# Kernel optimization log

Hardware: AMD Instinct MI355X
Metric: run time of the kernel (lower is better)

## Reference

```python
"""Hybrid decoder trunk: DEPTH post-norm (DeepNorm) layers, each with parallel head groups.

Per layer i (x is the residual stream, already layer-normalised):
  x <- LN(alpha*x + 0.5*SwiGLU_1(x))                      macaron first half-step FFN
  x <- LN(alpha*x + W_out [NSA | DiffAttn | FoX](x W_in))   parallel head groups, concatenated
  x <- LN(alpha*x + 0.5*SwiGLU_2(x))                      macaron second half-step FFN
  x <- x + sigmoid(x W_g + b_g) * (p[i] W_p)              per-layer input embedding
Inputs: x (BATCH, SEQ, D_MODEL) f32, p (DEPTH, BATCH, SEQ, PLE_DIM) f32, stacked per-layer weights.
Output: (BATCH, SEQ, D_MODEL).
"""
import math
import jax, jax.numpy as jnp
from jax import lax
import numpy as np

D_MODEL = 1024
BATCH = 32
SEQ = 2048
DEPTH = 2

HEAD_DIM = 64
NSA_HEADS = 4
DIFF_HEADS = 4
FOX_HEADS = 8
NSA_WIDTH = NSA_HEADS * HEAD_DIM
DIFF_WIDTH = DIFF_HEADS * HEAD_DIM
FOX_WIDTH = FOX_HEADS * HEAD_DIM
MIX_WIDTH = NSA_WIDTH + DIFF_WIDTH + FOX_WIDTH
NSA_KV_HEADS = 1
NSA_GROUP = NSA_HEADS // NSA_KV_HEADS
NSA_BRANCHES = 3
CMP_BLOCK = 32
CMP_STRIDE = 16
CMP_HIDDEN = 256
SLC_BLOCK = 64
SLC_TOPK = 16
WINDOW = 512
DIFF_QK_DIM = HEAD_DIM // 2
DIFF_V_DIM = HEAD_DIM
D_FF = 2752
PLE_DIM = 256
ROPE_THETA = 10000.0
QUERY_BLOCK = 128
SLC_QUERY_BLOCK = 32
LN_EPS = 1e-5
NEG_BIG = -1e30
DEEPNORM_ALPHA = (2.0 * DEPTH) ** 0.25
DEEPNORM_BETA = (8.0 * DEPTH) ** -0.25
IN_SPLITS = (
    NSA_WIDTH,
    6 * NSA_KV_HEADS * HEAD_DIM,
    NSA_BRANCHES * NSA_HEADS,
    2 * DIFF_HEADS * DIFF_QK_DIM,
    2 * DIFF_HEADS * DIFF_QK_DIM,
    DIFF_HEADS * DIFF_V_DIM,
    FOX_WIDTH, FOX_WIDTH, FOX_WIDTH,
    FOX_HEADS,
)
IN_COLS = sum(IN_SPLITS)


def layer_norm(x, g, b):
    xf = x.astype(jnp.float32)
    mu = jnp.mean(xf, axis=-1, keepdims=True)
    var = jnp.mean(jnp.square(xf - mu), axis=-1, keepdims=True)
    return ((xf - mu) * lax.rsqrt(var + LN_EPS) * g.astype(jnp.float32) + b.astype(jnp.float32)).astype(x.dtype)


def rope(x, pos):
    d = x.shape[-1]
    inv = ROPE_THETA ** (-jnp.arange(0, d, 2, dtype=jnp.float32) / d)
    ang = pos.astype(jnp.float32)[:, None] * inv[None, :]
    cos = jnp.cos(ang)[:, None, :]
    sin = jnp.sin(ang)[:, None, :]
    xf = x.astype(jnp.float32)
    x1, x2 = xf[..., : d // 2], xf[..., d // 2:]
    return jnp.concatenate([x1 * cos - x2 * sin, x2 * cos + x1 * sin], axis=-1).astype(x.dtype)


def swiglu(x, w_gate, w_up, w_down):
    return (jax.nn.silu(x @ w_gate) * (x @ w_up)) @ w_down


def masked_softmax(s, mask):
    p = jax.nn.softmax(jnp.where(mask, s.astype(jnp.float32), NEG_BIG), axis=-1)
    return jnp.where(mask, p, 0.0)


def sweep(fn, n_blocks):
    out = jnp.moveaxis(lax.map(fn, jnp.arange(n_blocks)), 0, 1)
    return out.reshape((out.shape[0], -1) + out.shape[3:])


def cmp_to_slc_matrix(n_cmp, n_slc):
    c0 = np.arange(n_cmp) * CMP_STRIDE
    s0 = np.arange(n_slc) * SLC_BLOCK
    m = (c0[:, None] < s0[None, :] + SLC_BLOCK) & (c0[:, None] + CMP_BLOCK > s0[None, :])
    return jnp.asarray(m.astype(np.float32))


def nsa_attention(q, k_cmp, v_cmp, k_slc, v_slc, k_win, v_win, gates, pos_k, pos_v, phi_k1, phi_k2, phi_v1, phi_v2):
    B, S = q.shape[0], q.shape[1]
    scale = HEAD_DIM ** -0.5
    t = jnp.arange(S)
    n_cmp = (S - CMP_BLOCK) // CMP_STRIDE + 1
    starts = jnp.arange(n_cmp) * CMP_STRIDE
    idx = starts[:, None] + jnp.arange(CMP_BLOCK)[None, :]

    def compress(kv, pe, w1, w2):
        blk = kv[:, idx] + pe[:, None, :]
        blk = jnp.transpose(blk, (0, 1, 3, 2, 4)).reshape(B, n_cmp, NSA_KV_HEADS, CMP_BLOCK * HEAD_DIM)
        return jax.nn.gelu(blk @ w1) @ w2

    block_end = starts + CMP_BLOCK - 1
    kc = rope(compress(k_cmp, pos_k, phi_k1, phi_k2), block_end)
    vc = compress(v_cmp, pos_v, phi_v1, phi_v2)
    mask_c = block_end[None, :] <= t[:, None]
    s_c = jnp.einsum('bthgd,bchd->bhgtc', q, kc) * scale
    p_c = masked_softmax(s_c, mask_c)
    o_cmp = jnp.einsum('bhgtc,bchd->bthgd', p_c.astype(vc.dtype), vc)
    n_slc = S // SLC_BLOCK
    top = min(SLC_TOPK, n_slc)
    imp = jnp.sum(p_c, axis=2) @ cmp_to_slc_matrix(n_cmp, n_slc)
    j = jnp.arange(n_slc)[None, :]
    blk_t = (t // SLC_BLOCK)[:, None]
    forced = (j == 0) | (j == blk_t) | (j == blk_t - 1)
    valid = j * SLC_BLOCK <= t[:, None]
    score = jnp.where(forced, 1e9, jnp.where(valid, imp, -1.0))
    _, sel = lax.top_k(score, top)
    sel = jnp.transpose(sel, (0, 2, 1, 3))
    k_blk = jnp.transpose(k_slc.reshape(B, n_slc, SLC_BLOCK, NSA_KV_HEADS, HEAD_DIM), (0, 3, 1, 2, 4))
    v_blk = jnp.transpose(v_slc.reshape(B, n_slc, SLC_BLOCK, NSA_KV_HEADS, HEAD_DIM), (0, 3, 1, 2, 4))
    b_idx = jnp.arange(B)[:, None, None, None]
    h_idx = jnp.arange(NSA_KV_HEADS)[None, None, :, None]

    def slc_block(i):
        t0 = i * SLC_QUERY_BLOCK
        qb = lax.dynamic_slice_in_dim(q, t0, SLC_QUERY_BLOCK, axis=1)
        sb = lax.dynamic_slice_in_dim(sel, t0, SLC_QUERY_BLOCK, axis=1)
        kg = k_blk[b_idx, h_idx, sb]
        vg = v_blk[b_idx, h_idx, sb].reshape(B, SLC_QUERY_BLOCK, NSA_KV_HEADS, top * SLC_BLOCK, HEAD_DIM)
        key_pos = sb[..., None] * SLC_BLOCK + jnp.arange(SLC_BLOCK)
        tq = t0 + jnp.arange(SLC_QUERY_BLOCK)
        mask = (key_pos <= tq[None, :, None, None, None]).reshape(B, SLC_QUERY_BLOCK, NSA_KV_HEADS, 1, top * SLC_BLOCK)
        s = jnp.einsum('bqhgd,bqhkld->bqhgkl', qb, kg) * scale
        p = masked_softmax(s.reshape(B, SLC_QUERY_BLOCK, NSA_KV_HEADS, NSA_GROUP, top * SLC_BLOCK), mask)
        return jnp.einsum('bqhgn,bqhnd->bqhgd', p.astype(vg.dtype), vg)

    o_slc = sweep(slc_block, S // SLC_QUERY_BLOCK)
    k_pad = jnp.pad(k_win, ((0, 0), (WINDOW, 0), (0, 0), (0, 0)))
    v_pad = jnp.pad(v_win, ((0, 0), (WINDOW, 0), (0, 0), (0, 0)))

    def win_block(i):
        t0 = i * QUERY_BLOCK
        qb = lax.dynamic_slice_in_dim(q, t0, QUERY_BLOCK, axis=1)
        kb = lax.dynamic_slice_in_dim(k_pad, t0, WINDOW + QUERY_BLOCK, axis=1)
        vb = lax.dynamic_slice_in_dim(v_pad, t0, WINDOW + QUERY_BLOCK, axis=1)
        key_pos = t0 - WINDOW + jnp.arange(WINDOW + QUERY_BLOCK)
        tq = (t0 + jnp.arange(QUERY_BLOCK))[:, None]
        mask = (key_pos[None, :] <= tq) & (key_pos[None, :] > tq - WINDOW) & (key_pos[None, :] >= 0)
        s = jnp.einsum('bqhgd,bkhd->bhgqk', qb, kb) * scale
        p = masked_softmax(s, mask)
        return jnp.einsum('bhgqk,bkhd->bqhgd', p.astype(vb.dtype), vb)

    o_win = sweep(win_block, S // QUERY_BLOCK)
    out = gates[..., 0:1] * o_cmp + gates[..., 1:2] * o_slc + gates[..., 2:3] * o_win
    return out.reshape(B, S, NSA_WIDTH)


def diff_attention(q, k, v, lam_params, subln_g, lambda_init):
    B, S = q.shape[0], q.shape[1]
    lp = lam_params.astype(jnp.float32)
    lam = jnp.exp(jnp.sum(lp[0] * lp[1])) - jnp.exp(jnp.sum(lp[2] * lp[3])) + lambda_init
    scale = DIFF_QK_DIM ** -0.5
    kpos = jnp.arange(S)

    def block(i):
        t0 = i * QUERY_BLOCK
        qb = lax.dynamic_slice_in_dim(q, t0, QUERY_BLOCK, axis=1)
        mask = kpos[None, :] <= (t0 + jnp.arange(QUERY_BLOCK))[:, None]
        s = jnp.einsum('bqhcd,bkhcd->bhcqk', qb, k) * scale
        p = masked_softmax(s, mask)
        a = p[:, :, 0] - lam * p[:, :, 1]
        return jnp.einsum('bhqk,bkhd->bqhd', a.astype(v.dtype), v)

    o = sweep(block, S // QUERY_BLOCK).astype(jnp.float32)
    o = o * lax.rsqrt(jnp.mean(jnp.square(o), axis=-1, keepdims=True) + LN_EPS) * subln_g.astype(jnp.float32)
    o = o * (1.0 - lambda_init)
    return o.astype(v.dtype).reshape(B, S, DIFF_WIDTH)


def forgetting_attention(q, k, v, f_logit):
    B, S = q.shape[0], q.shape[1]
    c = jnp.cumsum(jax.nn.log_sigmoid(f_logit.astype(jnp.float32)), axis=1)
    cT = jnp.transpose(c, (0, 2, 1))
    scale = HEAD_DIM ** -0.5
    kpos = jnp.arange(S)

    def block(i):
        t0 = i * QUERY_BLOCK
        qb = lax.dynamic_slice_in_dim(q, t0, QUERY_BLOCK, axis=1)
        cq = lax.dynamic_slice_in_dim(cT, t0, QUERY_BLOCK, axis=2)
        mask = kpos[None, :] <= (t0 + jnp.arange(QUERY_BLOCK))[:, None]
        s = jnp.einsum('bqhd,bkhd->bhqk', qb, k).astype(jnp.float32) * scale + (cq[..., :, None] - cT[..., None, :])
        p = masked_softmax(s, mask)
        return jnp.einsum('bhqk,bkhd->bqhd', p.astype(v.dtype), v)

    return sweep(block, S // QUERY_BLOCK).reshape(B, S, FOX_WIDTH)


def hybrid_mixer(x, w_in, fox_b_f, nsa_pos_k, nsa_pos_v, nsa_phi_k1, nsa_phi_k2, nsa_phi_v1, nsa_phi_v2,
                 diff_lambda, diff_subln_g, w_out, lambda_init):
    B, S, _ = x.shape
    pos = jnp.arange(S, dtype=jnp.int32)
    proj = x @ w_in
    offsets = np.cumsum(IN_SPLITS)[:-1].tolist()
    nsa_q, nsa_kv, nsa_g, diff_q, diff_k, diff_v, fox_q, fox_k, fox_v, fox_f = jnp.split(proj, offsets, axis=-1)
    q = rope(nsa_q.reshape(B, S, NSA_HEADS, HEAD_DIM), pos).reshape(B, S, NSA_KV_HEADS, NSA_GROUP, HEAD_DIM)
    kv = nsa_kv.reshape(B, S, 6, NSA_KV_HEADS, HEAD_DIM)
    gates = jax.nn.sigmoid(nsa_g.reshape(B, S, NSA_KV_HEADS, NSA_GROUP, NSA_BRANCHES))
    o_nsa = nsa_attention(q, kv[:, :, 0], kv[:, :, 1], rope(kv[:, :, 2], pos), kv[:, :, 3],
                          rope(kv[:, :, 4], pos), kv[:, :, 5], gates,
                          nsa_pos_k, nsa_pos_v, nsa_phi_k1, nsa_phi_k2, nsa_phi_v1, nsa_phi_v2)
    dq = rope(diff_q.reshape(B, S, 2 * DIFF_HEADS, DIFF_QK_DIM), pos).reshape(B, S, DIFF_HEADS, 2, DIFF_QK_DIM)
    dk = rope(diff_k.reshape(B, S, 2 * DIFF_HEADS, DIFF_QK_DIM), pos).reshape(B, S, DIFF_HEADS, 2, DIFF_QK_DIM)
    o_diff = diff_attention(dq, dk, diff_v.reshape(B, S, DIFF_HEADS, DIFF_V_DIM), diff_lambda, diff_subln_g, lambda_init)
    o_fox = forgetting_attention(fox_q.reshape(B, S, FOX_HEADS, HEAD_DIM), fox_k.reshape(B, S, FOX_HEADS, HEAD_DIM),
                                 fox_v.reshape(B, S, FOX_HEADS, HEAD_DIM), fox_f + fox_b_f)
    return jnp.concatenate([o_nsa, o_diff, o_fox], axis=-1) @ w_out


def setup_inputs(seed: int = 0) -> dict:
    key = jax.random.key(seed)
    ks = iter(jax.random.split(key, 32))
    L = DEPTH

    def nrm(shape, scale):
        return jax.random.normal(next(ks), shape, jnp.float32) * scale

    return {
        "x": nrm((BATCH, SEQ, D_MODEL), 1.0),
        "p": nrm((DEPTH, BATCH, SEQ, PLE_DIM), 1.0),
        "ln_g": 1.0 + nrm((L, 3, D_MODEL), 0.01),
        "ln_b": nrm((L, 3, D_MODEL), 0.01),
        "ffn1_w_gate": nrm((L, D_MODEL, D_FF), D_MODEL ** -0.5),
        "ffn1_w_up": nrm((L, D_MODEL, D_FF), D_MODEL ** -0.5),
        "ffn1_w_down": nrm((L, D_FF, D_MODEL), DEEPNORM_BETA * D_FF ** -0.5),
        "ffn2_w_gate": nrm((L, D_MODEL, D_FF), D_MODEL ** -0.5),
        "ffn2_w_up": nrm((L, D_MODEL, D_FF), D_MODEL ** -0.5),
        "ffn2_w_down": nrm((L, D_FF, D_MODEL), DEEPNORM_BETA * D_FF ** -0.5),
        "w_in": nrm((L, D_MODEL, IN_COLS), D_MODEL ** -0.5),
        "fox_b_f": 2.0 + nrm((L, FOX_HEADS), 0.1),
        "nsa_pos_k": nrm((L, CMP_BLOCK, HEAD_DIM), 0.02),
        "nsa_pos_v": nrm((L, CMP_BLOCK, HEAD_DIM), 0.02),
        "nsa_phi_k1": nrm((L, CMP_BLOCK * HEAD_DIM, CMP_HIDDEN), (CMP_BLOCK * HEAD_DIM) ** -0.5),
        "nsa_phi_k2": nrm((L, CMP_HIDDEN, HEAD_DIM), CMP_HIDDEN ** -0.5),
        "nsa_phi_v1": nrm((L, CMP_BLOCK * HEAD_DIM, CMP_HIDDEN), (CMP_BLOCK * HEAD_DIM) ** -0.5),
        "nsa_phi_v2": nrm((L, CMP_HIDDEN, HEAD_DIM), CMP_HIDDEN ** -0.5),
        "diff_lambda": nrm((L, 4, DIFF_QK_DIM), 0.1),
        "diff_subln_g": 1.0 + nrm((L, DIFF_V_DIM), 0.01),
        "w_out": nrm((L, MIX_WIDTH, D_MODEL), DEEPNORM_BETA * MIX_WIDTH ** -0.5),
        "ple_w_gate": nrm((L, D_MODEL, D_MODEL), D_MODEL ** -0.5),
        "ple_b_gate": nrm((L, D_MODEL), 0.01),
        "ple_w_proj": nrm((L, PLE_DIM, D_MODEL), PLE_DIM ** -0.5),
    }


def reference(x, p, ln_g, ln_b, ffn1_w_gate, ffn1_w_up, ffn1_w_down, ffn2_w_gate, ffn2_w_up, ffn2_w_down,
              w_in, fox_b_f, nsa_pos_k, nsa_pos_v, nsa_phi_k1, nsa_phi_k2, nsa_phi_v1, nsa_phi_v2,
              diff_lambda, diff_subln_g, w_out, ple_w_gate, ple_b_gate, ple_w_proj):
    for i in range(DEPTH):
        lambda_init = 0.8 - 0.6 * math.exp(-0.3 * i)
        h = 0.5 * swiglu(x, ffn1_w_gate[i], ffn1_w_up[i], ffn1_w_down[i])
        x = layer_norm(DEEPNORM_ALPHA * x + h, ln_g[i, 0], ln_b[i, 0])
        h = hybrid_mixer(x, w_in[i], fox_b_f[i], nsa_pos_k[i], nsa_pos_v[i], nsa_phi_k1[i], nsa_phi_k2[i],
                         nsa_phi_v1[i], nsa_phi_v2[i], diff_lambda[i], diff_subln_g[i], w_out[i], lambda_init)
        x = layer_norm(DEEPNORM_ALPHA * x + h, ln_g[i, 1], ln_b[i, 1])
        h = 0.5 * swiglu(x, ffn2_w_gate[i], ffn2_w_up[i], ffn2_w_down[i])
        x = layer_norm(DEEPNORM_ALPHA * x + h, ln_g[i, 2], ln_b[i, 2])
        x = x + jax.nn.sigmoid(x @ ple_w_gate[i] + ple_b_gate[i]) * (p[i] @ ple_w_proj[i])
    return x
```

## Files before the change

### kernel.hip

```cpp
#include <hip/hip_runtime.h>
#include <hip/hip_cooperative_groups.h>
#include <cstdio>
#include <cstdint>
#include <cmath>
namespace cg = cooperative_groups;

constexpr size_t K_WS_BIG = (size_t)484 << 20, K_WS_TBL = (size_t)1 << 20, K_TB_COS64 = 0, K_TB_SIN64 = 256 * 1024, K_TB_COS32 = 512 * 1024, K_TB_SIN32 = 640 * 1024;

namespace pg8 {
#define PG8_LAS __attribute__((address_space(3)))
typedef unsigned short bf16_t;
typedef short bf16x8 __attribute__((ext_vector_type(8)));
typedef float f32x4 __attribute__((ext_vector_type(4)));
typedef unsigned u32x4 __attribute__((ext_vector_type(4)));
constexpr int BM = 256, BK = 64, HALF = 128, HTB = HALF * BK * 2  , STAGE_BYTES = 8 * HTB, NXCD = 8, WGM = 8;

__host__ __device__ __forceinline__ int lds_byte(int r, int c) { const int st = (r >> 4) * 2 + (c >> 5), rr = r & 15, cc = c & 31, ob = rr * 64 + cc * 2; return st * 1024 + (ob ^ (((ob >> 9) & 1) << 5)); }
__host__ __device__ __forceinline__ void stage_rc(int b, int& R, int& C) { const int st = b / 1024, sb = b % 1024, swz = sb ^ (((sb >> 9) & 1) << 5); R = (st >> 1) * 16 + swz / 64; C = (st & 1) * 32 + (swz % 64) / 2; }
__host__ __device__ __forceinline__ int perm32(int rho) { const int n = rho >> 4, i = rho & 15; return 8 * (i >> 2) + 4 * n + (i & 3); }

struct Unit { int pm, pn; };
struct Gemm { const bf16_t* A; const bf16_t* Bt; int M, N, K; };

struct StaticOrder {
    int nM, nN, nwg, G, c;
    __host__ __device__ void init(int M, int N, int G_, int c_) { nM = M / BM; nN = N / BM; nwg = nM * nN; G = G_; c = c_; }
    __host__ __device__ bool next(int i, Unit& u) const {
        const long L = (long)i * G + c; if (L >= nwg) return false;
        int wgid = (int)L; { const int q = nwg / NXCD, r = nwg % NXCD, xcd = wgid % NXCD, off = wgid / NXCD; wgid = (xcd < r ? xcd * (q + 1) : r * (q + 1) + (xcd - r) * q) + off; }
        const int nig = WGM * nN, gid = wgid / nig, fm = gid * WGM, gsz = (nM - fm) < WGM ? (nM - fm) : WGM;
        u.pm = fm + ((wgid % nig) % gsz); u.pn = (wgid % nig) / gsz; return true;
    }
    __device__ __forceinline__ void a_ready(const Unit&) const {}
    __device__ __forceinline__ void done(const Unit&) const {}
};

__device__ __forceinline__ unsigned cvt_pk_bf16(float lo, float hi) { unsigned r; asm volatile("v_cvt_pk_bf16_f32 %0, %1, %2" : "=v"(r) : "v"(lo), "v"(hi)); return r; }
typedef unsigned u32x2 __attribute__((ext_vector_type(2)));
typedef float f32x2 __attribute__((ext_vector_type(2)));
struct EpiBf16 {
    static constexpr bool PERM = true, AFTER_DRAIN = false;
    bf16_t* O; int ldc;
    __device__ __forceinline__ void operator()(const f32x4 (&acc)[2][2][4][2], const Unit& u, int wr, int wc, int fr, int fq) const {
        const int row0 = u.pm * BM + wr * 64 + fr; const int col0 = u.pn * BM + wc * 32 + 8 * fq;
#pragma unroll
        for (int ai = 0; ai < 2; ++ai)
#pragma unroll
            for (int m = 0; m < 4; ++m) { bf16_t* rowp = O + (size_t)(row0 + ai * HALF + m * 16) * ldc + col0;
#pragma unroll
                for (int bj = 0; bj < 2; ++bj) { const f32x4 v0 = acc[ai][bj][m][0], v1 = acc[ai][bj][m][1];
                    u32x4 w; w.x = cvt_pk_bf16(v0[0], v0[1]); w.y = cvt_pk_bf16(v0[2], v0[3]); w.z = cvt_pk_bf16(v1[0], v1[1]); w.w = cvt_pk_bf16(v1[2], v1[3]);
                    *(u32x4*)(rowp + bj * HALF) = w; } __builtin_amdgcn_sched_barrier(0); }
    }
};
__device__ __forceinline__ int proj_seg_type(int s) { return (s < 4 || s == 6 || s == 8) ? 1 : ((s >= 10 && s < 18) ? 2 : 0); }
struct EpiProjRope {
    static constexpr bool PERM = true, AFTER_DRAIN = false;
    unsigned char* ws; int ldc;
    __device__ __forceinline__ void operator()(const f32x4 (&acc)[2][2][4][2], const Unit& u, int wr, int wc, int fr, int fq) const {
        asm volatile("" : "+v"(fr), "+v"(fq));
        unsigned char* w_ = ws; asm volatile("" : "+s"(w_));
        bf16_t* O = (bf16_t*)(w_ + ::K_WS_BIG); const float* cos64 = (const float*)(w_ + ::K_WS_TBL + ::K_TB_COS64); const float* sin64 = (const float*)(w_ + ::K_WS_TBL + ::K_TB_SIN64);
        const float* cos32 = (const float*)(w_ + ::K_WS_TBL + ::K_TB_COS32); const float* sin32 = (const float*)(w_ + ::K_WS_TBL + ::K_TB_SIN32);
        const int s = u.pn * 4 + wc, ty = proj_seg_type(s);
        const int row0 = u.pm * BM + wr * 64 + fr;
        const int d0 = (ty == 2) ? 64 * s + 32 * (fq >> 1) + 8 * (fq & 1) : 64 * s + 8 * fq;
        const int dstep = (ty == 2) ? 16 : 32;
        const float* ct = (ty == 2) ? cos32 : cos64; const float* st = (ty == 2) ? sin32 : sin64;
        const int tw = (ty == 2) ? 16 : 32, i0 = (ty == 2) ? 8 * (fq & 1) : 8 * fq;
#pragma unroll
        for (int ai = 0; ai < 2; ++ai)
#pragma unroll
            for (int m = 0; m < 4; ++m) { const int row = row0 + ai * HALF + m * 16; bf16_t* rowp = O + (size_t)row * ldc + d0; const int pos = row & 2047;
#pragma unroll
                for (int n = 0; n < 2; ++n) { f32x4 x1 = acc[ai][0][m][n], x2 = acc[ai][1][m][n];
                    if (ty != 0) { const f32x4 cv = *(const f32x4*)(ct + pos * tw + i0 + 4 * n), sv = *(const f32x4*)(st + pos * tw + i0 + 4 * n);
                        const f32x4 y1 = x1 * cv - x2 * sv, y2 = x2 * cv + x1 * sv; x1 = y1; x2 = y2; }
                    u32x2 w; w.x = cvt_pk_bf16(x1[0], x1[1]); w.y = cvt_pk_bf16(x1[2], x1[3]); *(u32x2*)(rowp + 4 * n) = w;
                    w.x = cvt_pk_bf16(x2[0], x2[1]); w.y = cvt_pk_bf16(x2[2], x2[3]); *(u32x2*)(rowp + dstep + 4 * n) = w;
                    __builtin_amdgcn_sched_barrier(0); } }
    }
};
__device__ __forceinline__ float silu_mul(float g, float uu) { return g * uu * __builtin_amdgcn_rcpf(1.0f + __builtin_amdgcn_exp2f(-1.44269504f * g)); }
struct EpiSwiGLU {
    static constexpr bool PERM = true, AFTER_DRAIN = false;
    bf16_t* H; int ldh;
    __device__ __forceinline__ void operator()(const f32x4 (&acc)[2][2][4][2], const Unit& u, int wr, int wc, int fr, int fq) const {
        const int row0 = u.pm * BM + wr * 64 + fr; const int col0 = u.pn * HALF + wc * 32 + 8 * fq;
#pragma unroll
        for (int ai = 0; ai < 2; ++ai)
#pragma unroll
            for (int m = 0; m < 4; ++m) { bf16_t* rowp = H + (size_t)(row0 + ai * HALF + m * 16) * ldh + col0;
                const f32x4 g0 = acc[ai][0][m][0], g1 = acc[ai][0][m][1], u0 = acc[ai][1][m][0], u1 = acc[ai][1][m][1];
                u32x4 w; w.x = cvt_pk_bf16(silu_mul(g0[0], u0[0]), silu_mul(g0[1], u0[1])); w.y = cvt_pk_bf16(silu_mul(g0[2], u0[2]), silu_mul(g0[3], u0[3]));
                w.z = cvt_pk_bf16(silu_mul(g1[0], u1[0]), silu_mul(g1[1], u1[1])); w.w = cvt_pk_bf16(silu_mul(g1[2], u1[2]), silu_mul(g1[3], u1[3]));
                *(u32x4*)rowp = w; __builtin_amdgcn_sched_barrier(0); }
    }
};
struct EpiResid {
    static constexpr bool PERM = false, AFTER_DRAIN = false;
    const float* X; float* Y; float alpha, s; const bf16_t* XBs; const float* g; const float* b;
    const float* ST_unused = nullptr;
    __device__ __forceinline__ void operator()(const f32x4 (&acc)[2][2][4][2], const Unit& u, int wr, int wc, int fr, int fq) const {
        const int col0 = u.pn * BM + wc * 32 + 4 * fq;
#pragma unroll
        for (int ai = 0; ai < 2; ++ai)
#pragma unroll
            for (int m = 0; m < 4; ++m) { const int row = u.pm * BM + ai * HALF + wr * 64 + m * 16 + fr; const size_t off = (size_t)row * 1024 + col0;
#pragma unroll
                for (int bj = 0; bj < 2; ++bj)
#pragma unroll
                    for (int n = 0; n < 2; ++n) { f32x4 xv;
                        if (XBs) { const u32x2 pw = *(const u32x2*)(XBs + off + bj * HALF + n * 16); xv[0] = __uint_as_float(pw.x << 16); xv[1] = __uint_as_float(pw.x & 0xffff0000u); xv[2] = __uint_as_float(pw.y << 16); xv[3] = __uint_as_float(pw.y & 0xffff0000u); }
                        else xv = *(const f32x4*)(X + off + bj * HALF + n * 16);
                        *(f32x4*)(Y + off + bj * HALF + n * 16) = xv * alpha + acc[ai][bj][m][n] * s; } }
    }
};
struct EpiPle {
    static constexpr bool PERM = false, AFTER_DRAIN = false;
    const bf16_t* XBs; float* OUT; bf16_t* XB; const float* bias; const bf16_t* PP;
    __device__ __forceinline__ void operator()(const f32x4 (&acc)[2][2][4][2], const Unit& u, int wr, int wc, int fr, int fq) const {
        const int col0 = u.pn * BM + wc * 32 + 4 * fq;
#pragma unroll
        for (int ai = 0; ai < 2; ++ai)
#pragma unroll
            for (int m = 0; m < 4; ++m) { const int row = u.pm * BM + ai * HALF + wr * 64 + m * 16 + fr; const size_t off = (size_t)row * 1024 + col0;
#pragma unroll
                for (int bj = 0; bj < 2; ++bj)
#pragma unroll
                    for (int n = 0; n < 2; ++n) { const int co = bj * HALF + n * 16;
                        f32x4 xv; { const u32x2 xw = *(const u32x2*)(XBs + off + co); xv[0] = __uint_as_float(xw.x << 16); xv[1] = __uint_as_float(xw.x & 0xffff0000u); xv[2] = __uint_as_float(xw.y << 16); xv[3] = __uint_as_float(xw.y & 0xffff0000u); }
                        const f32x4 bv = *(const f32x4*)(bias + col0 + co);
                        const u32x2 pw = *(const u32x2*)(PP + off + co);
                        f32x4 pv; pv[0] = __uint_as_float(pw.x << 16); pv[1] = __uint_as_float(pw.x & 0xffff0000u); pv[2] = __uint_as_float(pw.y << 16); pv[3] = __uint_as_float(pw.y & 0xffff0000u);
                        f32x4 o;
#pragma unroll
                        for (int e = 0; e < 4; ++e) { const float z = acc[ai][bj][m][n][e] + bv[e]; const float sg = __builtin_amdgcn_rcpf(1.0f + __builtin_amdgcn_exp2f(-1.44269504f * z)); o[e] = xv[e] + sg * pv[e]; }
                        *(f32x4*)(OUT + off + co) = o;
                        if (XB) { u32x2 w; w.x = cvt_pk_bf16(o[0], o[1]); w.y = cvt_pk_bf16(o[2], o[3]); *(u32x2*)(XB + off + co) = w; } } }
    }
};
template <class Epi, class Sched, bool ALIGN_EPI = false, bool SP2 = false>
__device__ __forceinline__ void gemm_phase(PG8_LAS unsigned char* lds, const Gemm g, const Sched& S, const Epi& E, const int tid_in) {
    int tid_ = tid_in; asm volatile("" : "+v"(tid_));
    const int tid = tid_, wid = __builtin_amdgcn_readfirstlane(tid >> 6), lane = tid & 63, wr = wid >> 2, wc = wid & 3, fr = lane & 15, fq = lane >> 4;
    const int K = g.K, nt = K / BK;
    unsigned voffA[2], voffB[2];
#pragma unroll
    for (int i = 0; i < 2; ++i) { int R, C; stage_rc(tid * 16 + i * 8192, R, C); const int Rb = Epi::PERM ? ((R & ~31) + perm32(R & 31)) : R;
        voffA[i] = (unsigned)(R * K + C) * 2u; voffB[i] = (unsigned)(Rb * K + C) * 2u; }
    const size_t kstep = (size_t)(BK * 2);
    const size_t hstep = (size_t)HALF * K * 2;
    const size_t tstep = 2 * hstep;
    const unsigned ldsw = (unsigned)wid * 1024u;
    const int aoff = lds_byte(wr * 64 + fr, fq * 8), boff = lds_byte(wc * 32 + fr, fq * 8);
#define PG8_SA(b, h) (((b) * 2 + (h)) * HTB)
#define PG8_SB(b, h) ((4 + (b) * 2 + (h)) * HTB)
#define PG8_STAGE(bufoff, gbase, voff) do { _Pragma("unroll") for (int _i = 0; _i < 2; ++_i) \
        __builtin_amdgcn_global_load_lds((const unsigned*)((const char*)(gbase) + (voff)[_i]), (PG8_LAS unsigned*)(lds + (bufoff) + ldsw + _i * 8192), 16, 0, 0); } while (0)
#define PG8_LDA(dst, b, h) do { _Pragma("unroll") for (int m = 0; m < 4; ++m) _Pragma("unroll") for (int k = 0; k < 2; ++k) dst[m][k] = *(const PG8_LAS bf16x8*)(lds + PG8_SA(b, h) + aoff + m * 2048 + k * 1024); } while (0)
#define PG8_LDB(dst, b, h) do { _Pragma("unroll") for (int n = 0; n < 2; ++n) _Pragma("unroll") for (int k = 0; k < 2; ++k) dst[n][k] = *(const PG8_LAS bf16x8*)(lds + PG8_SB(b, h) + boff + n * 2048 + k * 1024); } while (0)
#define PG8_MMA(ai, bj, At, Bt) do { __builtin_amdgcn_s_setprio(1); _Pragma("unroll") for (int m = 0; m < 4; ++m) _Pragma("unroll") for (int n = 0; n < 2; ++n) _Pragma("unroll") for (int k = 0; k < 2; ++k) \
        acc[ai][bj][m][n] = __builtin_amdgcn_mfma_f32_16x16x32_bf16(Bt[n][k], At[m][k], acc[ai][bj][m][n], 0, 0, 0); __builtin_amdgcn_s_setprio(0); } while (0)
#define PG8_WAIT_V(n) asm volatile("s_waitcnt vmcnt(" #n ")" ::: "memory")
#define PG8_WAIT_L(n) asm volatile("s_waitcnt lgkmcnt(" #n ")" ::: "memory")
#define PG8_BAR __builtin_amdgcn_s_barrier()
#define PG8_SCHED __builtin_amdgcn_sched_barrier(0)
    Unit cur, nxt; int ui = 0;
    if (!S.next(0, cur)) return;
    f32x4 acc[2][2][4][2];
#pragma unroll
    for (int a = 0; a < 2; ++a)
#pragma unroll
        for (int b = 0; b < 2; ++b)
#pragma unroll
            for (int m = 0; m < 4; ++m)
#pragma unroll
                for (int n = 0; n < 2; ++n) acc[a][b][m][n] = (f32x4){0.f, 0.f, 0.f, 0.f};
    bf16x8 At[4][2], B0[2][2], B1[2][2];
    const char* cA = (const char*)g.A + (size_t)cur.pm * tstep; const char* cB = (const char*)g.Bt + (size_t)cur.pn * tstep;
    S.a_ready(cur);
    if constexpr (SP2) {
        PG8_STAGE(PG8_SB(0, 0), cB, voffB); PG8_STAGE(PG8_SB(0, 1), cB + hstep, voffB); PG8_STAGE(PG8_SA(0, 0), cA, voffA); PG8_STAGE(PG8_SA(0, 1), cA + hstep, voffA);
        if (wr == 1) PG8_BAR;
        PG8_WAIT_V(2); PG8_BAR;
        PG8_STAGE(PG8_SB(1, 0), cB + kstep, voffB); PG8_STAGE(PG8_SA(1, 0), cA + kstep, voffA); PG8_STAGE(PG8_SB(1, 1), cB + hstep + kstep, voffB);
        PG8_WAIT_V(6); PG8_BAR;
    } else {
        PG8_STAGE(PG8_SB(0, 0), cB, voffB); PG8_STAGE(PG8_SA(0, 0), cA, voffA); PG8_STAGE(PG8_SB(0, 1), cB + hstep, voffB); PG8_STAGE(PG8_SA(0, 1), cA + hstep, voffA);
        if (wr == 1) PG8_BAR;
        PG8_WAIT_V(4); PG8_BAR;
        PG8_STAGE(PG8_SB(1, 0), cB + kstep, voffB); PG8_STAGE(PG8_SA(1, 0), cA + kstep, voffA); PG8_STAGE(PG8_SB(1, 1), cB + hstep + kstep, voffB);
        PG8_WAIT_V(6); PG8_BAR;
    }
    for (;;) {
        const bool has_next = S.next(ui + 1, nxt);
        const char* nA = has_next ? (const char*)g.A + (size_t)nxt.pm * tstep : cA; const char* nB = has_next ? (const char*)g.Bt + (size_t)nxt.pn * tstep : cB;
        for (int t = 0; t < nt; t += 2) {
            const bool last = (t == nt - 2);
            const char* a1 = cA + (size_t)(t + 1) * kstep;
            const char* a2 = last ? nA : cA + (size_t)(t + 2) * kstep; const char* b2 = last ? nB : cB + (size_t)(t + 2) * kstep;
            const char* a3 = a2 + kstep; const char* b3 = b2 + kstep;
            if (last && has_next) S.a_ready(nxt);
            if constexpr (SP2) {
            PG8_LDB(B0, 0, 0); PG8_LDB(B1, 0, 1); PG8_SCHED; PG8_LDA(At, 0, 0); PG8_STAGE(PG8_SA(1, 1), a1 + hstep, voffA);
            PG8_WAIT_V(8); PG8_WAIT_L(0); PG8_BAR; PG8_MMA(0, 0, At, B0); PG8_MMA(0, 1, At, B1); PG8_BAR; PG8_SCHED;
            PG8_LDA(At, 0, 1); PG8_STAGE(PG8_SB(0, 0), b2, voffB); PG8_STAGE(PG8_SB(0, 1), b2 + hstep, voffB); PG8_STAGE(PG8_SA(0, 0), a2, voffA);
            PG8_WAIT_V(8); PG8_WAIT_L(0); PG8_BAR; PG8_MMA(1, 0, At, B0); PG8_MMA(1, 1, At, B1); PG8_BAR; PG8_SCHED;
            PG8_LDB(B0, 1, 0); PG8_LDB(B1, 1, 1); PG8_SCHED; PG8_LDA(At, 1, 0); PG8_STAGE(PG8_SA(0, 1), a2 + hstep, voffA);
            PG8_WAIT_V(8); PG8_WAIT_L(0); PG8_BAR; PG8_MMA(0, 0, At, B0); PG8_MMA(0, 1, At, B1); PG8_BAR; PG8_SCHED;
            PG8_LDA(At, 1, 1); PG8_STAGE(PG8_SB(1, 0), b3, voffB); PG8_STAGE(PG8_SB(1, 1), b3 + hstep, voffB); PG8_STAGE(PG8_SA(1, 0), a3, voffA);
            PG8_WAIT_V(8); PG8_WAIT_L(0); PG8_BAR; PG8_MMA(1, 0, At, B0); PG8_MMA(1, 1, At, B1); PG8_BAR; PG8_SCHED;
            } else {
            PG8_LDB(B0, 0, 0); PG8_SCHED; PG8_LDA(At, 0, 0); PG8_STAGE(PG8_SA(1, 1), a1 + hstep, voffA);
            PG8_WAIT_L(8); PG8_BAR; PG8_WAIT_L(0); PG8_MMA(0, 0, At, B0); PG8_BAR; PG8_SCHED;
            PG8_LDB(B1, 0, 1); PG8_STAGE(PG8_SB(0, 0), b2, voffB);
            PG8_BAR; PG8_WAIT_L(0); PG8_MMA(0, 1, At, B1); PG8_BAR;
            PG8_LDA(At, 0, 1); PG8_STAGE(PG8_SA(0, 0), a2, voffA);
            PG8_BAR; PG8_WAIT_L(0); PG8_MMA(1, 0, At, B0); PG8_BAR; PG8_SCHED;
            PG8_STAGE(PG8_SB(0, 1), b2 + hstep, voffB);
            PG8_WAIT_V(6); PG8_BAR; PG8_MMA(1, 1, At, B1); PG8_BAR;
            PG8_LDB(B0, 1, 0); PG8_SCHED; PG8_LDA(At, 1, 0); PG8_STAGE(PG8_SA(0, 1), a2 + hstep, voffA);
            PG8_WAIT_L(8); PG8_BAR; PG8_WAIT_L(0); PG8_MMA(0, 0, At, B0); PG8_BAR; PG8_SCHED;
            PG8_LDB(B1, 1, 1); PG8_STAGE(PG8_SB(1, 0), b3, voffB);
            PG8_BAR; PG8_WAIT_L(0); PG8_MMA(0, 1, At, B1); PG8_BAR;
            PG8_LDA(At, 1, 1); PG8_STAGE(PG8_SA(1, 0), a3, voffA);
            PG8_BAR; PG8_WAIT_L(0); PG8_MMA(1, 0, At, B0); PG8_BAR; PG8_SCHED;
            PG8_STAGE(PG8_SB(1, 1), b3 + hstep, voffB);
            PG8_WAIT_V(6); PG8_BAR; PG8_MMA(1, 1, At, B1); PG8_BAR;
            }
        }
        if constexpr (ALIGN_EPI) { if (wr == 0) PG8_BAR; }
        if constexpr (!Epi::AFTER_DRAIN) { E(acc, cur, wr, wc, fr, fq); S.done(cur); }
        if (!has_next) break;
#pragma unroll
        for (int a = 0; a < 2; ++a)
#pragma unroll
            for (int b = 0; b < 2; ++b)
#pragma unroll
                for (int m = 0; m < 4; ++m)
#pragma unroll
                    for (int n = 0; n < 2; ++n) acc[a][b][m][n] = (f32x4){0.f, 0.f, 0.f, 0.f};
        cur = nxt; cA = nA; cB = nB; ++ui;
        if constexpr (ALIGN_EPI) { if (wr == 1) PG8_BAR; }
    }
    PG8_WAIT_V(0);
    if constexpr (!ALIGN_EPI) { if (wr == 0) PG8_BAR; }
    PG8_BAR;
    if constexpr (Epi::AFTER_DRAIN) { E.fused(acc, cur, wr, wc, fr, fq, lds, wid, lane); S.done(cur); }
#undef PG8_SA
#undef PG8_SB
#undef PG8_STAGE
#undef PG8_LDA
#undef PG8_LDB
#undef PG8_MMA
#undef PG8_WAIT_V
#undef PG8_WAIT_L
#undef PG8_BAR
#undef PG8_SCHED
}
}
#define DI __device__ __forceinline__
#define LAS __attribute__((address_space(3)))
typedef unsigned short bf16_t;
typedef short bf16x8 __attribute__((ext_vector_type(8)));
typedef short s16x4 __attribute__((ext_vector_type(4)));
typedef float f32x2 __attribute__((ext_vector_type(2)));
typedef float f32x4 __attribute__((ext_vector_type(4)));
typedef float f32x16 __attribute__((ext_vector_type(16)));
typedef unsigned u32x2 __attribute__((ext_vector_type(2)));
typedef unsigned u32x4 __attribute__((ext_vector_type(4)));
typedef __bf16 bf16x2_t __attribute__((ext_vector_type(2)));

constexpr int DM = 1024, BATCH = 32, SEQ = 2048, DEPTH = 2, MTOK = BATCH * SEQ, DFF = 2752, DFFP = 2816, NUP = 2 * DFFP, NPROJ = 3072, PLED = 256;
constexpr int IN_COLS = 2964;
constexpr int C_NQ = 0, C_NKV = 256, C_DQ = 640, C_DK = 896, C_DV = 1152, C_FQ = 1408, C_FK = 1920, C_FV = 2432, C_NG = 2944, C_FF = 2956;
constexpr float LN_EPS = 1e-5f;
constexpr float DN_ALPHA = 1.41421356237f;
constexpr float LOG2E = 1.44269504089f;

constexpr size_t MiB = 1u << 20;
constexpr size_t WS_CTL = 0;
constexpr size_t WS_TBL = 1 * MiB;
constexpr size_t TB_COS64 = 0, TB_SIN64 = 256 * 1024, TB_COS32 = 512 * 1024, TB_SIN32 = 640 * 1024, TB_CBIAS = 768 * 1024, TB_LAM = 772 * 1024;
constexpr size_t WS_KC = 2 * MiB, WS_VC = 2 * MiB + 512 * 1024;
constexpr size_t WS_SEL = 3 * MiB;
constexpr size_t WS_CKL = 4 * MiB;
constexpr size_t WS_W = 8 * MiB, W_LAYER = 46 * MiB;
constexpr size_t W_UP1 = 0, W_DN1 = 11 * MiB, W_UP2 = W_DN1 + 5632 * 1024, W_DN2 = W_UP2 + 11 * MiB, W_IN = W_DN2 + 5632 * 1024, W_OUT = W_IN + 6 * MiB,
                 W_PLEG = W_OUT + 2 * MiB, W_PLEP = W_PLEG + 2 * MiB, W_K1 = W_PLEP + 512 * 1024, W_V1 = W_K1 + 1 * MiB, W_K2 = W_V1 + 1 * MiB, W_V2 = W_K2 + 32 * 1024;
static_assert(W_V2 + 32 * 1024 <= W_LAYER, "weights fit");
constexpr size_t WS_XB = 100 * MiB;
constexpr size_t WS_PB = 228 * MiB;
constexpr size_t WS_OCMP = 292 * MiB;
constexpr size_t WS_MIX = 356 * MiB;
constexpr size_t WS_BIG = 484 * MiB;
constexpr size_t WS_END = 868 * MiB;
constexpr size_t WS_LNST = 6 * MiB;
static_assert(K_WS_BIG == WS_BIG && K_WS_TBL == WS_TBL && K_TB_COS64 == TB_COS64 && K_TB_SIN64 == TB_SIN64 && K_TB_COS32 == TB_COS32 && K_TB_SIN32 == TB_SIN32, "epilogue offsets");
constexpr int CW_QUEUE = 64;

DI unsigned pk2(float lo, float hi) { f32x2 v = {lo, hi}; return __builtin_bit_cast(unsigned, __builtin_convertvector(v, bf16x2_t)); }
DI float bf2f(bf16_t h) { return __uint_as_float((unsigned)h << 16); }
DI bf16_t f2bf(float f) { return (bf16_t)(pk2(f, 0.f) & 0xffffu); }
DI float wave_sum(float v) {
#pragma unroll
    for (int o = 1; o < 64; o <<= 1) v += __shfl_xor(v, o);
    return v;
}
DI int crow(int i, int hh) { return (i & 3) + 8 * (i >> 2) + 4 * hh; }
#define MFMA32(a, b, c) __builtin_amdgcn_mfma_f32_32x32x16_bf16((a), (b), (c), 0, 0, 0)
#define MFMA16(a, b, c) __builtin_amdgcn_mfma_f32_16x16x32_bf16((a), (b), (c), 0, 0, 0)
#define LDS_WAIT() asm volatile("s_waitcnt lgkmcnt(0)" ::: "memory")

struct Args {
    const float* in[24]; float* out; unsigned char* ws; int ph_lo, ph_hi;
};
typedef const __attribute__((address_space(4))) Args* ARGP;
struct Ctx {
    int tid, lane, wave, bid, G;
    unsigned char* ws; LAS unsigned char* lds;
};

DI void tr_item(const float* W, int ldn, int Ksrc, int srccol, bf16_t* WT, int ldk, int k0, int nrow0, LAS float* scr, int lane) {
#pragma unroll
    for (int i = 0; i < 32; ++i) { const int kk = 2 * i + (lane >> 5), k = k0 + kk; float v = 0.f; if (srccol >= 0 && k < Ksrc) v = W[(size_t)k * ldn + srccol]; scr[kk * 33 + (lane & 31)] = v; }
    LDS_WAIT();
    const int c = lane & 7;
#pragma unroll
    for (int j = 0; j < 4; ++j) { const int n = (lane >> 3) + 8 * j; const LAS float* s = scr + (8 * c) * 33 + n;
        u32x4 o; o.x = pk2(s[0 * 33], s[1 * 33]); o.y = pk2(s[2 * 33], s[3 * 33]); o.z = pk2(s[4 * 33], s[5 * 33]); o.w = pk2(s[6 * 33], s[7 * 33]);
        *(u32x4*)(WT + (size_t)(nrow0 + n) * ldk + k0 + 8 * c) = o; }
    LDS_WAIT();
}
DI int proj_col_of_row(int n) { const int tile = n >> 8, bj = (n >> 7) & 1, wc = (n >> 5) & 3, j = n & 31, sg = tile * 4 + wc;
    return (sg >= 10 && sg < 18) ? 64 * sg + 32 * (j >> 4) + 16 * bj + (j & 15) : 64 * sg + 32 * bj + j; }
DI int win_map(int n) { return n < 640 ? n : (n < 2944 ? n + 12 : (n < 2956 ? n - 2944 + 640 : (n < 2964 ? n : -1))); }

DI void prep_phase(const Ctx& C, ARGP a) {
    LAS float* scr = (LAS float*)(C.lds + C.wave * 16384);
    const int gw = C.bid * 8 + C.wave, NGW = C.G * 8, lane = C.lane;
    constexpr int I_UP = 16 * 176, I_DN = 44 * 32, I_IN = 16 * 96, I_SQ = 16 * 32, I_PP = 4 * 32, I_P1 = 32 * 8, I_P2 = 4 * 2;
    constexpr int PER_LAYER = 2 * I_UP + 2 * I_DN + I_IN + 2 * I_SQ + I_PP + 2 * I_P1 + 2 * I_P2;
    for (int it = gw; it < DEPTH * PER_LAYER; it += NGW) {
        const int L = it / PER_LAYER; int r = it % PER_LAYER;
        unsigned char* wb = C.ws + WS_W + (size_t)L * W_LAYER;
        if (r < 2 * I_UP) { const int f = r / I_UP; r %= I_UP; const int kb = r / 176, nb = r % 176; const int n = 32 * nb + (lane & 31);
            const int pn = n >> 8, bj = (n >> 7) & 1, hid = 128 * pn + (n & 127);
            const float* src = a->in[(f ? 7 : 4) + bj] + (size_t)L * DM * DFF;
            tr_item(src, DFF, DM, hid < DFF ? hid : -1, (bf16_t*)(wb + (f ? W_UP2 : W_UP1)), DM, 64 * kb, 32 * nb, scr, lane); continue; }
        r -= 2 * I_UP;
        if (r < 2 * I_DN) { const int f = r / I_DN; r %= I_DN; const int kb = r / 32, nb = r % 32;
            const float* src = a->in[f ? 9 : 6] + (size_t)L * DFF * DM;
            tr_item(src, DM, DFF, 32 * nb + (lane & 31), (bf16_t*)(wb + (f ? W_DN2 : W_DN1)), DFFP, 64 * kb, 32 * nb, scr, lane); continue; }
        r -= 2 * I_DN;
        if (r < I_IN) { const int kb = r / 96, nb = r % 96;
            tr_item(a->in[10] + (size_t)L * DM * IN_COLS, IN_COLS, DM, win_map(proj_col_of_row(32 * nb + (lane & 31))), (bf16_t*)(wb + W_IN), DM, 64 * kb, 32 * nb, scr, lane); continue; }
        r -= I_IN;
        if (r < 2 * I_SQ) { const int f = r / I_SQ; r %= I_SQ; const int kb = r / 32, nb = r % 32;
            tr_item(a->in[f ? 21 : 20] + (size_t)L * DM * DM, DM, DM, 32 * nb + (lane & 31), (bf16_t*)(wb + (f ? W_PLEG : W_OUT)), DM, 64 * kb, 32 * nb, scr, lane); continue; }
        r -= 2 * I_SQ;
        if (r < I_PP) { const int kb = r / 32, nb = r % 32;
            tr_item(a->in[23] + (size_t)L * PLED * DM, DM, PLED, 32 * nb + (lane & 31), (bf16_t*)(wb + W_PLEP), PLED, 64 * kb, 32 * nb, scr, lane); continue; }
        r -= I_PP;
        if (r < 2 * I_P1) { const int f = r / I_P1; r %= I_P1; const int kb = r / 8, nb = r % 8;
            tr_item(a->in[f ? 16 : 14] + (size_t)L * 2048 * 256, 256, 2048, 32 * nb + (lane & 31), (bf16_t*)(wb + (f ? W_V1 : W_K1)), 2048, 64 * kb, 32 * nb, scr, lane); continue; }
        r -= 2 * I_P1;
        { const int f = r / I_P2; r %= I_P2; const int kb = r / 2, nb = r % 2;
            tr_item(a->in[f ? 17 : 15] + (size_t)L * 256 * 64, 64, 256, 32 * nb + (lane & 31), (bf16_t*)(wb + (f ? W_V2 : W_K2)), 256, 64 * kb, 32 * nb, scr, lane); }
    }
    const size_t gt = (size_t)C.bid * 512 + C.tid, NT = (size_t)C.G * 512;
    { const float* x = a->in[0]; bf16_t* xb = (bf16_t*)(C.ws + WS_XB); const float* p = a->in[1]; bf16_t* pb = (bf16_t*)(C.ws + WS_PB);
      constexpr size_t NX = (size_t)MTOK * DM / 8, NP = (size_t)DEPTH * MTOK * PLED / 8;
      for (size_t i0 = gt; i0 < NX + NP; i0 += 4 * NT) { f32x4 v[4][2];
#pragma unroll
          for (int q = 0; q < 4; ++q) { size_t i = i0 + q * NT; if (i >= NX + NP) i = gt; const float* src = i < NX ? x + i * 8 : p + (i - NX) * 8; v[q][0] = *(const f32x4*)src; v[q][1] = *(const f32x4*)(src + 4); }
#pragma unroll
          for (int q = 0; q < 4; ++q) { size_t i = i0 + q * NT; if (i >= NX + NP) i = gt; bf16_t* dst = i < NX ? xb + i * 8 : pb + (i - NX) * 8;
              u32x4 o; o.x = pk2(v[q][0][0], v[q][0][1]); o.y = pk2(v[q][0][2], v[q][0][3]); o.z = pk2(v[q][1][0], v[q][1][1]); o.w = pk2(v[q][1][2], v[q][1][3]); *(u32x4*)dst = o; } } }
    { float* tb = (float*)(C.ws + WS_TBL);
      for (size_t i = gt; i < (size_t)SEQ * 48; i += NT) {
          int pos, k; float inv; const bool big = i < (size_t)SEQ * 32; size_t j;
          if (big) { j = i; pos = (int)(i >> 5); k = (int)(i & 31); inv = exp2f(-(float)k * (13.2877123795f / 32.0f)); }
          else { j = i - (size_t)SEQ * 32; pos = (int)(j >> 4); k = (int)(j & 15); inv = exp2f(-(float)k * (13.2877123795f / 16.0f)); }
          const float ang = (float)pos * inv; double rv = (double)ang * 0.15915494309189535; rv -= floor(rv); const float fr = (float)rv;
          const float cs = __builtin_amdgcn_cosf(fr), sn = __builtin_amdgcn_sinf(fr);
          if (big) { tb[TB_COS64 / 4 + j] = cs; tb[TB_SIN64 / 4 + j] = sn; } else { tb[TB_COS32 / 4 + j] = cs; tb[TB_SIN32 / 4 + j] = sn; } } }
    { float* cb = (float*)(C.ws + WS_TBL + TB_CBIAS);
      for (int o = gw; o < DEPTH * 2 * 256; o += NGW) { const int L = o >> 9, kv = (o >> 8) & 1, n = o & 255;
          const float* pe = a->in[kv ? 13 : 12] + (size_t)L * 2048; const float* w1 = a->in[kv ? 16 : 14] + (size_t)L * 2048 * 256;
          float s = 0.f; for (int k = lane; k < 2048; k += 64) s += pe[k] * w1[(size_t)k * 256 + n];
          s = wave_sum(s); if (lane == 0) cb[o] = s; } }
    if (C.bid == 0 && C.tid < DEPTH) { const int L = C.tid; const float* lp = a->in[18] + L * 128; float s1 = 0.f, s2 = 0.f;
        for (int k = 0; k < 32; ++k) { s1 += lp[k] * lp[32 + k]; s2 += lp[64 + k] * lp[96 + k]; }
        const float li = 0.8f - 0.6f * expf(-0.3f * (float)L);
        ((float*)(C.ws + WS_TBL + TB_LAM))[L] = expf(s1) - expf(s2) + li; }
}

DI void ln_phase(const Ctx& C, const float* X, bf16_t* XB, const float* g, const float* b) {
    const int gw = C.bid * 8 + C.wave, NGW = C.G * 8, lane = C.lane;
    f32x4 gv[4], bv[4];
#pragma unroll
    for (int j = 0; j < 4; ++j) { gv[j] = *(const f32x4*)(g + 4 * lane + 256 * j); bv[j] = *(const f32x4*)(b + 4 * lane + 256 * j); }
    for (int m = gw; m < MTOK; m += NGW) {
        const float* xr = X + (size_t)m * DM + 4 * lane; f32x4 v[4]; float s = 0.f;
#pragma unroll
        for (int j = 0; j < 4; ++j) { v[j] = *(const f32x4*)(xr + 256 * j); s += (v[j][0] + v[j][1]) + (v[j][2] + v[j][3]); }
        const float mean = wave_sum(s) * (1.f / DM); float s2 = 0.f;
#pragma unroll
        for (int j = 0; j < 4; ++j) { v[j] = v[j] - mean; s2 += (v[j][0] * v[j][0] + v[j][1] * v[j][1]) + (v[j][2] * v[j][2] + v[j][3] * v[j][3]); }
        const float rstd = 1.0f / sqrtf(wave_sum(s2) * (1.f / DM) + LN_EPS);
        bf16_t* xo = XB + (size_t)m * DM + 4 * lane;
#pragma unroll
        for (int j = 0; j < 4; ++j) { const f32x4 o = v[j] * rstd * gv[j] + bv[j];
            u32x2 w; w.x = pk2(o[0], o[1]); w.y = pk2(o[2], o[3]); *(u32x2*)(xo + 256 * j) = w; }
    }
}
#define XLAS __attribute__((address_space(3)))
#define XB_TMO      128
#define XB_XCNT(j)  (256  + 64 * (j))
#define XB_XSUB(j)  (1280 + 64 * (j))
#define XB_XGEN(j)  (2304 + 64 * (j))
#define XB_TOP      3328
#define XB_TOPGEN   3392
#define XCD_BAR_WORDS 3456
#define XB_SPIN_CAP (1u << 18)

__device__ __forceinline__ unsigned xb_ld(unsigned* p)              { return __hip_atomic_load(p, __ATOMIC_RELAXED, __HIP_MEMORY_SCOPE_AGENT); }
__device__ __forceinline__ unsigned xb_add(unsigned* p, unsigned v) { return __hip_atomic_fetch_add(p, v, __ATOMIC_RELAXED, __HIP_MEMORY_SCOPE_AGENT); }
__device__ __forceinline__ unsigned xb_xcc_id() { return (unsigned)__builtin_amdgcn_s_getreg((3 << 11) | 20) & 0xFu; }
#define XB_SPIN(cond, bar) do { unsigned _sp = 0; while (cond) { __builtin_amdgcn_s_sleep(1); \
    if ((++_sp & 255u) == 0u) { if (xb_ld(&(bar)[XB_TMO])) break; if (_sp > XB_SPIN_CAP) { atomicAdd(&(bar)[XB_TMO], 1u); break; } } } } while (0)

struct XcdBarrier {
    unsigned* bar; unsigned x;
    volatile XLAS unsigned* st;
};

__device__ __forceinline__ XcdBarrier xcd_barrier_post(unsigned* bar, volatile XLAS unsigned* st) {
    XcdBarrier b; b.bar = bar; b.x = xb_xcc_id(); b.st = st;
    if (threadIdx.x == 0) (void)xb_add(&bar[XB_XCNT(b.x)], 1u);
    return b;
}
__device__ __forceinline__ void xcd_barrier_complete(unsigned* bar, unsigned x, unsigned& nloc, unsigned& nx) {
    const unsigned G = gridDim.x * gridDim.y * gridDim.z;
    unsigned sum, cnt, mine, sp = 0u;
    for (;;) {
        sum = 0u; cnt = 0u; mine = 0u;
#pragma unroll
        for (unsigned j = 0; j < 16; ++j) { const unsigned c = xb_ld(&bar[XB_XCNT(j)]); sum += c; cnt += (c > 0u) ? 1u : 0u; mine = (j == x) ? c : mine; }
        if (sum == G) break;
        __builtin_amdgcn_s_sleep(1);
        if ((++sp & 255u) == 0u) { if (xb_ld(&bar[XB_TMO])) break; if (sp > XB_SPIN_CAP) { atomicAdd(&bar[XB_TMO], 1u); break; } }
    }
    nloc = mine > 0u ? mine : 1u; nx = cnt > 0u ? cnt : 1u;
}

__device__ __forceinline__ void xcd_barrier(const XcdBarrier& b) {
    asm volatile("s_waitcnt vmcnt(0)" ::: "memory");
    __syncthreads();
    if (threadIdx.x == 0) {
        unsigned* bar = b.bar;
        __builtin_amdgcn_s_waitcnt(0);
        unsigned nloc = b.st[0], nx = b.st[1];
        if (nloc == 0u) { xcd_barrier_complete(bar, b.x, nloc, nx); b.st[0] = nloc; b.st[1] = nx; }
        const unsigned old = xb_add(&bar[XB_XSUB(b.x)], 1u);
        const unsigned gen = old / nloc;
        if (old + 1u == (gen + 1u) * nloc) {
            __builtin_amdgcn_fence(__ATOMIC_RELEASE, "agent");
            asm volatile("s_waitcnt vmcnt(0)" ::: "memory");
            const unsigned og = xb_add(&bar[XB_TOP], 1u);
            const unsigned tg = og / nx;
            if (og + 1u == (tg + 1u) * nx) xb_add(&bar[XB_TOPGEN], 1u);
            else XB_SPIN(xb_ld(&bar[XB_TOPGEN]) == tg, bar);
            __builtin_amdgcn_fence(__ATOMIC_ACQUIRE, "agent");
            xb_add(&bar[XB_XGEN(b.x)], 1u);
            asm volatile("s_waitcnt vmcnt(0)" ::: "memory");
        } else {
            XB_SPIN(xb_ld(&bar[XB_XGEN(b.x)]) == gen, bar);
            __builtin_amdgcn_fence(__ATOMIC_ACQUIRE, "agent");
            asm volatile("s_waitcnt vmcnt(0)" ::: "memory");
        }
    }
    __syncthreads();
}
DI float gelu_tanh(float x) { const float z = 0.7978845608f * (x + 0.044715f * x * x * x); const float e = __builtin_amdgcn_exp2f(2.0f * LOG2E * z); return 0.5f * x * (2.0f - 2.0f * __builtin_amdgcn_rcpf(e + 1.0f)); }

DI void cmp_mlp_unit(const Ctx& C, const bf16_t* proj, int b, int cgp, int kv, const bf16_t* W1t, const bf16_t* W2t, const float* bias, bf16_t* outp, const float* cos64, const float* sin64) {
    constexpr int SP = 72, HP = 264;
    LAS bf16_t* span = (LAS bf16_t*)C.lds;
    LAS bf16_t* Hs = (LAS bf16_t*)(C.lds + 528 * SP * 2);
    LAS float* Os = (LAS float*)(C.lds + 528 * SP * 2 + 32 * HP * 2);
    const int tid = C.tid, lane = C.lane, w = C.wave, row16 = lane & 15, quad = lane >> 4;
    const int t0 = 512 * cgp;
    for (int idx = tid; idx < 528 * 8; idx += 512) { const int tr = idx >> 3, ch = idx & 7, t = t0 + tr; u32x4 v = {0u, 0u, 0u, 0u};
        if (t < SEQ) v = *(const u32x4*)(proj + (size_t)(b * SEQ + t) * NPROJ + C_NKV + kv * 64 + ch * 8);
        *(LAS u32x4*)(span + tr * SP + ch * 8) = v; }
    __syncthreads();
    f32x4 acc[2][2];
#pragma unroll
    for (int i = 0; i < 2; ++i)
#pragma unroll
        for (int j = 0; j < 2; ++j) acc[i][j] = (f32x4){0.f, 0.f, 0.f, 0.f};
    const bf16_t* wb0 = W1t + (size_t)(32 * w + row16) * 2048 + quad * 8;
#pragma unroll 4
    for (int ks = 0; ks < 64; ++ks) { const int l = ks >> 1, dq = ks & 1, k0 = l * 64 + 32 * dq;
        const bf16x8 b0 = *(const bf16x8*)(wb0 + k0), b1 = *(const bf16x8*)(wb0 + 16 * 2048 + k0);
        const bf16x8 a0 = *(const LAS bf16x8*)(span + (16 * row16 + l) * SP + 32 * dq + quad * 8);
        const bf16x8 a1 = *(const LAS bf16x8*)(span + (16 * (16 + row16) + l) * SP + 32 * dq + quad * 8);
        acc[0][0] = MFMA16(a0, b0, acc[0][0]); acc[0][1] = MFMA16(a0, b1, acc[0][1]); acc[1][0] = MFMA16(a1, b0, acc[1][0]); acc[1][1] = MFMA16(a1, b1, acc[1][1]); }
#pragma unroll
    for (int mi = 0; mi < 2; ++mi)
#pragma unroll
        for (int ni = 0; ni < 2; ++ni) { const int n = 32 * w + 16 * ni + row16; const float bs = bias[n];
#pragma unroll
            for (int j = 0; j < 4; ++j) Hs[(16 * mi + quad * 4 + j) * HP + n] = f2bf(gelu_tanh(acc[mi][ni][j] + bs)); }
    __syncthreads();
    { const int mt = w >> 2, nt = w & 3; f32x4 a2 = {0.f, 0.f, 0.f, 0.f};
#pragma unroll
      for (int ks = 0; ks < 8; ++ks) { const bf16x8 av = *(const LAS bf16x8*)(Hs + (16 * mt + row16) * HP + 32 * ks + quad * 8);
          const bf16x8 bv = *(const bf16x8*)(W2t + (size_t)(16 * nt + row16) * 256 + 32 * ks + quad * 8); a2 = MFMA16(av, bv, a2); }
#pragma unroll
      for (int j = 0; j < 4; ++j) Os[(16 * mt + quad * 4 + j) * 64 + 16 * nt + row16] = a2[j]; }
    __syncthreads();
    { const int c = tid >> 4, cglob = 32 * cgp + c; bf16_t* op = outp + (size_t)(b * 128 + cglob) * 64;
#pragma unroll
      for (int e = 0; e < 2; ++e) { const int i = (tid & 15) * 2 + e; float x1 = Os[c * 64 + i], x2 = Os[c * 64 + i + 32];
          if (cglob >= 127) { x1 = 0.f; x2 = 0.f; }
          else if (kv == 0) { const int pos = 16 * cglob + 31; const float cs = cos64[pos * 32 + i], sn = sin64[pos * 32 + i]; const float y1 = x1 * cs - x2 * sn, y2 = x2 * cs + x1 * sn; x1 = y1; x2 = y2; }
          op[i] = f2bf(x1); op[i + 32] = f2bf(x2); } }
    __syncthreads();
}

DI void attn_prep_phase(const Ctx& C, ARGP a, int L) {
    bf16_t* proj = (bf16_t*)(C.ws + WS_BIG);
    const float* tb = (const float*)(C.ws + WS_TBL);
    const float* cos64 = tb + TB_COS64 / 4; const float* sin64 = tb + TB_SIN64 / 4; const float* cos32 = tb + TB_COS32 / 4; const float* sin32 = tb + TB_SIN32 / 4;
    unsigned char* wb = C.ws + WS_W + (size_t)L * W_LAYER;
    for (int u = C.bid; u < BATCH * 4 * 2; u += C.G) { const int kv = u & 1, cgp = (u >> 1) & 3, b = u >> 3;
        cmp_mlp_unit(C, proj, b, cgp, kv, (const bf16_t*)(wb + (kv ? W_V1 : W_K1)), (const bf16_t*)(wb + (kv ? W_V2 : W_K2)),
                     (const float*)(C.ws + WS_TBL + TB_CBIAS) + (L * 2 + kv) * 256, (bf16_t*)(C.ws + (kv ? WS_VC : WS_KC)), cos64, sin64); }
    const int gw = C.bid * 8 + C.wave, NGW = C.G * 8, lane = C.lane;
    for (int u = gw; u < BATCH * 8; u += NGW) { const int b = u >> 3, h = u & 7; const float bf = a->in[11][L * 8 + h];
        float* ck = (float*)(C.ws + WS_CKL) + (size_t)u * SEQ + lane * 32; const bf16_t* fp = proj + (size_t)(b * SEQ + lane * 32) * NPROJ + C_FF + h;
        float run = 0.f; float loc[32];
#pragma unroll
        for (int i = 0; i < 32; ++i) { const float x = bf2f(fp[(size_t)i * NPROJ]) + bf; const float ls = fminf(x, 0.f) - log1pf(expf(-fabsf(x))); run += ls; loc[i] = run; }
        float incl = run;
#pragma unroll
        for (int o = 1; o < 64; o <<= 1) { const float t = __shfl_up(incl, o); if (lane >= o) incl += t; }
        const float base = incl - run;
#pragma unroll
        for (int i = 0; i < 32; ++i) ck[i] = (base + loc[i]) * LOG2E; }
}

constexpr int KP = 72;
DI void cmp_attn_phase(const Ctx& C, int L) {
    const bf16_t* proj = (const bf16_t*)(C.ws + WS_BIG);
    LAS bf16_t* Ks = (LAS bf16_t*)C.lds;
    LAS bf16_t* Vs = (LAS bf16_t*)(C.lds + 128 * KP * 2);
    LAS float* Ps = (LAS float*)(C.lds + 2 * 128 * KP * 2 + C.wave * 5120);
    LAS float* Sc = Ps + 8 * 128;
    const int tid = C.tid, lane = C.lane, w = C.wave, r = lane & 31, hh = lane >> 5;
    const float c1 = 0.125f * LOG2E;
    for (int ug = C.bid; ug < BATCH * 8; ug += C.G) {
        const int b = ug >> 3;
        __syncthreads();
        for (int idx = tid; idx < 128 * 8 * 2; idx += 512) { const int kvs = idx >> 10, rem = idx & 1023, c = rem >> 3, ch = rem & 7;
            const u32x4 v = *(const u32x4*)((const bf16_t*)(C.ws + (kvs ? WS_VC : WS_KC)) + (size_t)(b * 128 + c) * 64 + ch * 8);
            *(LAS u32x4*)((kvs ? Vs : Ks) + c * KP + ch * 8) = v; }
        __syncthreads();
        for (int uu = 0; uu < 4; ++uu) {
            const int t0 = ((ug & 7) * 4 + uu) * 64; const int tok = t0 + 8 * w + (r >> 2), g = r & 3; const size_t m = (size_t)b * SEQ + tok;
            bf16x8 qf[4];
#pragma unroll
            for (int s = 0; s < 4; ++s) qf[s] = *(const bf16x8*)(proj + m * NPROJ + C_NQ + g * 64 + 16 * s + 8 * hh);
            f32x16 p[4];
#pragma unroll
            for (int kt = 0; kt < 4; ++kt) { f32x16 acc;
#pragma unroll
                for (int i = 0; i < 16; ++i) acc[i] = 0.f;
#pragma unroll
                for (int s = 0; s < 4; ++s) { const bf16x8 kf = *(const LAS bf16x8*)(Ks + (32 * kt + r) * KP + 16 * s + 8 * hh); acc = MFMA32(kf, qf[s], acc); }
                p[kt] = acc; }
            float mx = -1e30f; const int climh = ((tok - 31) >> 4) - 4 * hh;
#pragma unroll
            for (int kt = 0; kt < 4; ++kt)
#pragma unroll
                for (int i = 0; i < 16; ++i) { const bool ok = (32 * kt + (i & 3) + 8 * (i >> 2)) <= climh; p[kt][i] = ok ? p[kt][i] : -INFINITY; mx = fmaxf(mx, p[kt][i]); }
            mx = fmaxf(mx, __shfl_xor(mx, 32));
            float sum = 0.f; const float off = mx * c1;
#pragma unroll
            for (int kt = 0; kt < 4; ++kt)
#pragma unroll
                for (int i = 0; i < 16; ++i) { const float e = __builtin_amdgcn_exp2f(p[kt][i] * c1 - off); p[kt][i] = e; sum += e; }
            sum += __shfl_xor(sum, 32);
            const float inv = (tok >= 31) ? 1.0f / sum : 0.f;
#pragma unroll
            for (int kt = 0; kt < 4; ++kt)
#pragma unroll
                for (int i = 0; i < 16; ++i) p[kt][i] *= inv;
            __builtin_amdgcn_sched_barrier(0);
            f32x16 o[2];
#pragma unroll
            for (int dt = 0; dt < 2; ++dt)
#pragma unroll
                for (int i = 0; i < 16; ++i) o[dt][i] = 0.f;
            const int i16 = lane & 15, q4 = i16 >> 2, pp = i16 & 3, blk = (lane >> 4) & 1;
            const LAS bf16_t* vb = Vs + (4 * hh + q4) * KP + 16 * blk + 4 * pp;
#pragma unroll
            for (int kt = 0; kt < 4; ++kt)
#pragma unroll
                for (int s = 0; s < 2; ++s) { u32x4 pw; pw.x = pk2(p[kt][8 * s], p[kt][8 * s + 1]); pw.y = pk2(p[kt][8 * s + 2], p[kt][8 * s + 3]); pw.z = pk2(p[kt][8 * s + 4], p[kt][8 * s + 5]); pw.w = pk2(p[kt][8 * s + 6], p[kt][8 * s + 7]);
                    const bf16x8 pf = __builtin_bit_cast(bf16x8, pw);
#pragma unroll
                    for (int dt = 0; dt < 2; ++dt) { const s16x4 lo = __builtin_amdgcn_ds_read_tr16_b64_v4i16((LAS s16x4*)(vb + (32 * kt + 16 * s) * KP + 32 * dt));
                        const s16x4 hi = __builtin_amdgcn_ds_read_tr16_b64_v4i16((LAS s16x4*)(vb + (32 * kt + 16 * s + 8) * KP + 32 * dt));
                        const bf16x8 vf = __builtin_shufflevector(lo, hi, 0, 1, 2, 3, 4, 5, 6, 7); o[dt] = MFMA32(vf, pf, o[dt]); } __builtin_amdgcn_sched_barrier(0); }
            __builtin_amdgcn_sched_barrier(0);
            { const float gl = bf2f(proj[m * NPROJ + C_NG + g * 3 + 0]); const float gate = 1.0f / (1.0f + __expf(-gl));
              float* op = (float*)(C.ws + WS_OCMP) + m * 256 + g * 64;
#pragma unroll
              for (int dt = 0; dt < 2; ++dt)
#pragma unroll
                  for (int g4 = 0; g4 < 4; ++g4) { f32x4 v; v[0] = o[dt][4 * g4] * gate; v[1] = o[dt][4 * g4 + 1] * gate; v[2] = o[dt][4 * g4 + 2] * gate; v[3] = o[dt][4 * g4 + 3] * gate;
                      *(f32x4*)(op + 32 * dt + 8 * g4 + 4 * hh) = v; } }
            __builtin_amdgcn_sched_barrier(0);
#pragma unroll
            for (int kt = 0; kt < 4; ++kt)
#pragma unroll
                for (int i = 0; i < 16; ++i) { float v = p[kt][i]; v += __shfl_xor(v, 1); v += __shfl_xor(v, 2); p[kt][i] = v; }
            __builtin_amdgcn_sched_barrier(0);
            if (g == 0) {
#pragma unroll
                for (int kt = 0; kt < 4; ++kt)
#pragma unroll
                    for (int g4 = 0; g4 < 4; ++g4) { f32x4 v; v[0] = p[kt][4 * g4]; v[1] = p[kt][4 * g4 + 1]; v[2] = p[kt][4 * g4 + 2]; v[3] = p[kt][4 * g4 + 3];
                        *(LAS f32x4*)(Ps + (r >> 2) * 128 + 32 * kt + 8 * g4 + 4 * hh) = v; } }
            LDS_WAIT();
            { const int tk = lane >> 3, jg = lane & 7; const int t = t0 + 8 * w + tk; const int blk_t = t >> 6;
              float sc[4];
#pragma unroll
              for (int jj = 0; jj < 4; ++jj) { const int j = 4 * jg + jj; float imp = 0.f;
#pragma unroll
                  for (int cc = -1; cc < 4; ++cc) { const int c = 4 * j + cc; if (c >= 0) imp += Ps[tk * 128 + c]; }
                  const bool forced = (j == 0) || (j == blk_t) || (j == blk_t - 1); const bool valid = (j * 64) <= t;
                  sc[jj] = forced ? 1e9f : (valid ? imp : -1.0f); Sc[tk * 32 + j] = sc[jj]; }
              LDS_WAIT();
              unsigned bits = 0u;
#pragma unroll
              for (int jj = 0; jj < 4; ++jj) { const int j = 4 * jg + jj; int cnt = 0;
                  for (int j2 = 0; j2 < 32; ++j2) { const float o2 = Sc[tk * 32 + j2]; cnt += (o2 > sc[jj] || (o2 == sc[jj] && j2 < j)) ? 1 : 0; }
                  if (cnt < 16) bits |= 1u << j; }
              bits |= __shfl_xor(bits, 1); bits |= __shfl_xor(bits, 2); bits |= __shfl_xor(bits, 4);
              if (jg == 0) ((unsigned*)(C.ws + WS_SEL))[(size_t)b * SEQ + t] = bits; }
            LDS_WAIT();
        }
    }
}
constexpr int AT_KBUF = 64 * KP * 2;
constexpr int AT_K0 = 0, AT_V0 = 2 * AT_KBUF, AT_C0 = 4 * AT_KBUF, AT_MISC = AT_C0 + 2 * 256;

template <bool BIAS, bool SEL, int NS>
DI void tile_step(const LAS bf16_t* Kl, const LAS bf16_t* Vl, const LAS float* Cl, const bf16x8 (&qf)[NS], f32x16 (&o)[2], float& m, float& l,
                  const float c1, const int mmode, const int key0, const int trow, const bool kill, const int hh) {
    f32x16 p[2];
#pragma unroll
    for (int kt = 0; kt < 2; ++kt) { f32x16 acc;
#pragma unroll
        for (int i = 0; i < 16; ++i) acc[i] = 0.f;
#pragma unroll
        for (int s = 0; s < NS; ++s) { const bf16x8 kf = *(const LAS bf16x8*)(Kl + 32 * kt * KP + 16 * s); acc = MFMA32(kf, qf[s], acc); }
        p[kt] = acc; }
    if (BIAS) {
        const f32x2 c1v = {c1, c1};
#pragma unroll
        for (int kt = 0; kt < 2; ++kt)
#pragma unroll
            for (int g4 = 0; g4 < 4; ++g4) { const f32x4 cv = *(const LAS f32x4*)(Cl + 32 * kt + 8 * g4);
                f32x2 a0 = {p[kt][4 * g4], p[kt][4 * g4 + 1]}, a1 = {p[kt][4 * g4 + 2], p[kt][4 * g4 + 3]};
                a0 = a0 * c1v - (f32x2){cv[0], cv[1]}; a1 = a1 * c1v - (f32x2){cv[2], cv[3]};
                p[kt][4 * g4] = a0[0]; p[kt][4 * g4 + 1] = a0[1]; p[kt][4 * g4 + 2] = a1[0]; p[kt][4 * g4 + 3] = a1[1]; }
    }
    const int lim = trow - key0 - 4 * hh;
    if (mmode == 1) {
#pragma unroll
        for (int kt = 0; kt < 2; ++kt)
#pragma unroll
            for (int i = 0; i < 16; ++i) p[kt][i] = ((32 * kt + (i & 3) + 8 * (i >> 2)) > lim) ? -INFINITY : p[kt][i];
    } else if (mmode == 2) {
#pragma unroll
        for (int kt = 0; kt < 2; ++kt)
#pragma unroll
            for (int i = 0; i < 16; ++i) p[kt][i] = ((32 * kt + (i & 3) + 8 * (i >> 2)) <= lim - 512) ? -INFINITY : p[kt][i];
    }
    if (SEL) { if (kill) {
#pragma unroll
        for (int kt = 0; kt < 2; ++kt)
#pragma unroll
            for (int i = 0; i < 16; ++i) p[kt][i] = -INFINITY; } }
    float mx = p[0][0];
#pragma unroll
    for (int kt = 0; kt < 2; ++kt)
#pragma unroll
        for (int i = 0; i < 16; ++i) mx = fmaxf(mx, p[kt][i]);
    mx = fmaxf(mx, __shfl_xor(mx, 32));
    const float mn = fmaxf(m, mx);
    float alpha, off, sc;
    if (BIAS) { alpha = __builtin_amdgcn_exp2f(m - mn); off = mn; sc = 1.0f; } else { alpha = __builtin_amdgcn_exp2f((m - mn) * c1); off = mn * c1; sc = c1; }
    m = mn;
    f32x2 rs2 = {0.f, 0.f}; const f32x2 scv = {sc, sc}, offv = {off, off};
#pragma unroll
    for (int kt = 0; kt < 2; ++kt)
#pragma unroll
        for (int i = 0; i < 16; i += 2) { f32x2 a = {p[kt][i], p[kt][i + 1]}; a = a * scv - offv; f32x2 e; e[0] = __builtin_amdgcn_exp2f(a[0]); e[1] = __builtin_amdgcn_exp2f(a[1]);
            p[kt][i] = e[0]; p[kt][i + 1] = e[1]; rs2 += e; }
    l = l * alpha + (rs2[0] + rs2[1]);
    const f32x2 av = {alpha, alpha};
#pragma unroll
    for (int dt = 0; dt < 2; ++dt)
#pragma unroll
        for (int i = 0; i < 16; i += 2) { f32x2 a = {o[dt][i], o[dt][i + 1]}; a = a * av; o[dt][i] = a[0]; o[dt][i + 1] = a[1]; }
#pragma unroll
    for (int kt = 0; kt < 2; ++kt)
#pragma unroll
        for (int s = 0; s < 2; ++s) { u32x4 pw; pw.x = pk2(p[kt][8 * s], p[kt][8 * s + 1]); pw.y = pk2(p[kt][8 * s + 2], p[kt][8 * s + 3]); pw.z = pk2(p[kt][8 * s + 4], p[kt][8 * s + 5]); pw.w = pk2(p[kt][8 * s + 6], p[kt][8 * s + 7]);
            const bf16x8 pf = __builtin_bit_cast(bf16x8, pw);
#pragma unroll
            for (int dt = 0; dt < 2; ++dt) { const s16x4 lo = __builtin_amdgcn_ds_read_tr16_b64_v4i16((LAS s16x4*)(Vl + (32 * kt + 16 * s) * KP + 32 * dt));
                const s16x4 hi = __builtin_amdgcn_ds_read_tr16_b64_v4i16((LAS s16x4*)(Vl + (32 * kt + 16 * s + 8) * KP + 32 * dt));
                const bf16x8 vf = __builtin_shufflevector(lo, hi, 0, 1, 2, 3, 4, 5, 6, 7); o[dt] = MFMA32(vf, pf, o[dt]); } }
}

struct TileRegs { u32x4 k, v; float c; };
template <bool BIAS>
DI void tile_gload(TileRegs& R, const bf16_t* kbase, const bf16_t* vbase, const float* cbase, int key0, int tid) {
    const size_t off = (size_t)(key0 + (tid >> 3)) * NPROJ + (tid & 7) * 8;
    R.k = *(const u32x4*)(kbase + off); R.v = *(const u32x4*)(vbase + off);
    if (BIAS) { if (tid < 64) R.c = cbase[key0 + tid]; }
}
template <bool BIAS>
DI void tile_lstore(const TileRegs& R, LAS unsigned char* lds, int buf, int tid) {
    const int o = ((tid >> 3) * KP + (tid & 7) * 8) * 2;
    *(LAS u32x4*)(lds + AT_K0 + buf * AT_KBUF + o) = R.k; *(LAS u32x4*)(lds + AT_V0 + buf * AT_KBUF + o) = R.v;
    if (BIAS) { if (tid < 64) *(LAS float*)(lds + AT_C0 + buf * 256 + tid * 4) = R.c; }
}

template <bool BIAS, bool SEL, int NS, int NMAP>
DI void flash_pass(const Ctx& C, const bf16_t* kbase, const bf16_t* vbase, const float* cbase, int j0, int j1, int wave_last, int lowtile,
                   const bf16x8 (&qf)[NMAP][NS], f32x16 (&o)[NMAP][2], float (&m)[NMAP], float (&l)[NMAP], float c1, int trow, unsigned selbits, int hh) {
    const int tid = C.tid, lane = C.lane, r = lane & 31;
    const int i16 = lane & 15, q4 = i16 >> 2, pp = i16 & 3, blk = (lane >> 4) & 1;
    TileRegs R;
    tile_gload<BIAS>(R, kbase, vbase, cbase, 64 * j0, tid);
    tile_lstore<BIAS>(R, C.lds, 0, tid);
    __syncthreads();
    int cur = 0;
    for (int j = j0; j <= j1; ++j) {
        if (j < j1) tile_gload<BIAS>(R, kbase, vbase, cbase, 64 * (j + 1), tid);
        if (j <= wave_last) {
            const LAS bf16_t* Kt = (const LAS bf16_t*)(C.lds + AT_K0 + cur * AT_KBUF);
            const LAS bf16_t* Vl = (const LAS bf16_t*)(C.lds + AT_V0 + cur * AT_KBUF) + (4 * hh + q4) * KP + 16 * blk + 4 * pp;
            const LAS float* Cl = (const LAS float*)(C.lds + AT_C0 + cur * 256) + 4 * hh;
            const int mmode = (j == wave_last) ? 1 : ((j == lowtile) ? 2 : 0);
            const bool kill = SEL ? (((selbits >> j) & 1u) == 0u) : false;
#pragma unroll
            for (int mp = 0; mp < NMAP; ++mp)
                tile_step<BIAS, SEL, NS>(Kt + r * KP + 8 * hh + mp * 32, Vl, Cl, qf[mp], o[mp], m[mp], l[mp], c1, mmode, 64 * j, trow, kill, hh);
        }
        if (j < j1) tile_lstore<BIAS>(R, C.lds, cur ^ 1, tid);
        __syncthreads();
        cur ^= 1;
    }
}

DI void store_row64(bf16_t* dst, const f32x16 (&v)[2], int hh) {
#pragma unroll
    for (int dt = 0; dt < 2; ++dt)
#pragma unroll
        for (int g4 = 0; g4 < 4; ++g4) { u32x2 w; w.x = pk2(v[dt][4 * g4], v[dt][4 * g4 + 1]); w.y = pk2(v[dt][4 * g4 + 2], v[dt][4 * g4 + 3]); *(u32x2*)(dst + 32 * dt + 8 * g4 + 4 * hh) = w; }
}

DI void attn_phase(const Ctx& C, ARGP a, int L) {
    const bf16_t* proj = (const bf16_t*)(C.ws + WS_BIG);
    bf16_t* mix = (bf16_t*)(C.ws + WS_MIX);
    unsigned* qctr = (unsigned*)(C.ws + WS_CTL) + CW_QUEUE + 64 * L;
    volatile LAS int* slot = (volatile LAS int*)(C.lds + AT_MISC);
    const int tid = C.tid, lane = C.lane, w = C.wave, r = lane & 31, hh = lane >> 5;
    for (;;) {
        __syncthreads();
        if (tid == 0) slot[0] = (int)atomicAdd(qctr, 1u);
        __syncthreads();
        const int idx = slot[0];
        if (idx >= 4096) break;
        const int qb8 = 7 - (idx >> 9), rem = idx & 511;
        if (rem >= 256) {
            const int r3 = rem - 256, b = r3 >> 3, h = r3 & 7; const int tok = 256 * qb8 + 32 * w + r; const size_t mrow = (size_t)b * SEQ + tok;
            bf16x8 qf[1][4];
#pragma unroll
            for (int s = 0; s < 4; ++s) qf[0][s] = *(const bf16x8*)(proj + mrow * NPROJ + C_FQ + h * 64 + 16 * s + 8 * hh);
            f32x16 o[1][2]; float m[1] = {-1e30f}, l[1] = {0.f};
#pragma unroll
            for (int dt = 0; dt < 2; ++dt)
#pragma unroll
                for (int i = 0; i < 16; ++i) o[0][dt][i] = 0.f;
            const bf16_t* kb = proj + (size_t)b * SEQ * NPROJ + C_FK + h * 64; const bf16_t* vb = proj + (size_t)b * SEQ * NPROJ + C_FV + h * 64;
            const float* cb = (const float*)(C.ws + WS_CKL) + (size_t)(b * 8 + h) * SEQ;
            flash_pass<true, false, 4, 1>(C, kb, vb, cb, 0, 4 * qb8 + 3, 4 * qb8 + (w >> 1), -1, qf, o, m, l, 0.125f * LOG2E, tok, 0xffffffffu, hh);
            const float lt = l[0] + __shfl_xor(l[0], 32); const float inv = 1.0f / lt;
#pragma unroll
            for (int dt = 0; dt < 2; ++dt)
#pragma unroll
                for (int i = 0; i < 16; ++i) o[0][dt][i] *= inv;
            store_row64(mix + mrow * DM + 512 + h * 64, o[0], hh);
        } else if (rem < 128) {
            const int b = rem >> 2, h = rem & 3; const int tok = 256 * qb8 + 32 * w + r; const size_t mrow = (size_t)b * SEQ + tok;
            bf16x8 qf[2][2];
#pragma unroll
            for (int mp = 0; mp < 2; ++mp)
#pragma unroll
                for (int s = 0; s < 2; ++s) qf[mp][s] = *(const bf16x8*)(proj + mrow * NPROJ + C_DQ + h * 64 + mp * 32 + 16 * s + 8 * hh);
            f32x16 o[2][2]; float m[2] = {-1e30f, -1e30f}, l[2] = {0.f, 0.f};
#pragma unroll
            for (int mp = 0; mp < 2; ++mp)
#pragma unroll
                for (int dt = 0; dt < 2; ++dt)
#pragma unroll
                    for (int i = 0; i < 16; ++i) o[mp][dt][i] = 0.f;
            const bf16_t* kb = proj + (size_t)b * SEQ * NPROJ + C_DK + h * 64; const bf16_t* vb = proj + (size_t)b * SEQ * NPROJ + C_DV + h * 64;
            flash_pass<false, false, 2, 2>(C, kb, vb, nullptr, 0, 4 * qb8 + 3, 4 * qb8 + (w >> 1), -1, qf, o, m, l, 0.17677669529f * LOG2E, tok, 0xffffffffu, hh);
            const float lam = ((const float*)(C.ws + WS_TBL + TB_LAM))[L]; const float li = 0.8f - 0.6f * expf(-0.3f * (float)L);
            const float i0 = 1.0f / (l[0] + __shfl_xor(l[0], 32)), i1 = lam / (l[1] + __shfl_xor(l[1], 32));
            float ss = 0.f;
#pragma unroll
            for (int dt = 0; dt < 2; ++dt)
#pragma unroll
                for (int i = 0; i < 16; ++i) { const float v = o[0][dt][i] * i0 - o[1][dt][i] * i1; o[0][dt][i] = v; ss += v * v; }
            ss += __shfl_xor(ss, 32);
            const float rms = (1.0f / sqrtf(ss * (1.0f / 64.0f) + LN_EPS)) * (1.0f - li);
            const float* sg = a->in[19] + L * 64;
#pragma unroll
            for (int dt = 0; dt < 2; ++dt)
#pragma unroll
                for (int g4 = 0; g4 < 4; ++g4) { const f32x4 gv = *(const f32x4*)(sg + 32 * dt + 8 * g4 + 4 * hh);
#pragma unroll
                    for (int e = 0; e < 4; ++e) o[0][dt][4 * g4 + e] *= rms * gv[e]; }
            store_row64(mix + mrow * DM + 256 + h * 64, o[0], hh);
        } else {
            const int r2 = rem - 128, b = r2 & 31, qb = 4 * qb8 + 3 - (r2 >> 5); const int tok = 64 * qb + 8 * w + (r >> 2), g = r & 3; const size_t mrow = (size_t)b * SEQ + tok;
            bf16x8 qf[1][4];
#pragma unroll
            for (int s = 0; s < 4; ++s) qf[0][s] = *(const bf16x8*)(proj + mrow * NPROJ + C_NQ + g * 64 + 16 * s + 8 * hh);
            const unsigned sel = ((const unsigned*)(C.ws + WS_SEL))[mrow];
            const bf16_t* pb = proj + (size_t)b * SEQ * NPROJ + C_NKV;
            f32x16 o[1][2], keep[2]; float m[1] = {-1e30f}, l[1] = {0.f};
#pragma unroll
            for (int dt = 0; dt < 2; ++dt)
#pragma unroll
                for (int i = 0; i < 16; ++i) o[0][dt][i] = 0.f;
            flash_pass<false, true, 4, 1>(C, pb + 128, pb + 192, nullptr, 0, qb, qb, -1, qf, o, m, l, 0.125f * LOG2E, tok, sel, hh);
            { const float g1 = 1.0f / (1.0f + __expf(-bf2f(proj[mrow * NPROJ + C_NG + g * 3 + 1]))); const float inv = g1 / (l[0] + __shfl_xor(l[0], 32));
              const float* oc = (const float*)(C.ws + WS_OCMP) + mrow * 256 + g * 64;
#pragma unroll
              for (int dt = 0; dt < 2; ++dt)
#pragma unroll
                  for (int g4 = 0; g4 < 4; ++g4) { const f32x4 cv = *(const f32x4*)(oc + 32 * dt + 8 * g4 + 4 * hh);
#pragma unroll
                      for (int e = 0; e < 4; ++e) { keep[dt][4 * g4 + e] = o[0][dt][4 * g4 + e] * inv + cv[e]; o[0][dt][4 * g4 + e] = 0.f; } } }
            m[0] = -1e30f; l[0] = 0.f;
            const int jlo = qb >= 8 ? qb - 8 : 0;
            flash_pass<false, false, 4, 1>(C, pb + 256, pb + 320, nullptr, jlo, qb, qb, qb >= 8 ? qb - 8 : -1, qf, o, m, l, 0.125f * LOG2E, tok, 0xffffffffu, hh);
            { const float g2 = 1.0f / (1.0f + __expf(-bf2f(proj[mrow * NPROJ + C_NG + g * 3 + 2]))); const float inv = g2 / (l[0] + __shfl_xor(l[0], 32));
#pragma unroll
              for (int dt = 0; dt < 2; ++dt)
#pragma unroll
                  for (int i = 0; i < 16; ++i) keep[dt][i] += o[0][dt][i] * inv; }
            store_row64(mix + mrow * DM + g * 64, keep, hh);
        }
    }
}
constexpr int LDS_BYTES = 147456;
constexpr int N_PHASES = 1 + 13 * DEPTH;

template <class Epi>
DI void run_gemm(const Ctx& C, const bf16_t* A, const bf16_t* Bt, int N, int K, const Epi& E, const bool opaque = false) {
    if (opaque) asm volatile("" : "+s"(K), "+s"(N));
    pg8::Gemm g{A, Bt, MTOK, N, K}; pg8::StaticOrder S; S.init(MTOK, N, C.G, C.bid);
    pg8::gemm_phase<Epi, pg8::StaticOrder, true, true>((LAS unsigned char*)C.lds, g, S, E, C.tid);
}

__global__ void __launch_bounds__(512, 2) mega_fwd(Args args_k) {
    const ARGP ap0 = (ARGP)__builtin_amdgcn_kernarg_segment_ptr();
    extern __shared__ __attribute__((aligned(16))) unsigned char lds_raw[];
    Ctx C; const int wave_s = __builtin_amdgcn_readfirstlane((int)threadIdx.x >> 6); C.wave = wave_s; C.lane = 0; C.tid = 0; C.bid = blockIdx.x; C.G = gridDim.x;
    C.ws = args_k.ws; C.lds = (LAS unsigned char*)lds_raw;
    cg::grid_group grid = cg::this_grid();
#define BST ((volatile LAS unsigned*)(C.lds + 131072 + 256))
    if (threadIdx.x < 2) BST[threadIdx.x] = 0u;
    __syncthreads();
    (void)xcd_barrier_post((unsigned*)(C.ws + WS_CTL) + 4096, BST);
    const int lo = args_k.ph_lo, hi = args_k.ph_hi;
    float* X = args_k.out;
    bf16_t* XB = (bf16_t*)(C.ws + WS_XB); bf16_t* BIG = (bf16_t*)(C.ws + WS_BIG); bf16_t* MIX = (bf16_t*)(C.ws + WS_MIX);
#define PH_BEGIN(k) if (lo <= (k) && (k) < hi) { ARGP args = ap0; asm volatile("" : "+s"(args)); { int l_ = (int)__builtin_amdgcn_mbcnt_hi(~0u, __builtin_amdgcn_mbcnt_lo(~0u, 0u)); asm volatile("" : "+v"(l_)); C.lane = l_; C.tid = wave_s * 64 + l_; }
#define PH_END(k) asm volatile("s_waitcnt vmcnt(0)" ::: "memory"); if ((k) + 1 < hi) { if ((k) == 0) grid.sync(); else { XcdBarrier xb_; xb_.bar = (unsigned*)(C.ws + WS_CTL) + 4096; xb_.x = xb_xcc_id(); xb_.st = BST; xcd_barrier(xb_); } } }
    PH_BEGIN(0) prep_phase(C, args); PH_END(0)
    for (int L = 0; L < DEPTH; ++L) {
        const int pb = 1 + 13 * L;
        unsigned char* wb = C.ws + WS_W + (size_t)L * W_LAYER;
        PH_BEGIN(pb + 0) { pg8::EpiSwiGLU E{BIG, DFFP}; run_gemm(C, L == 0 ? XB : MIX, (const bf16_t*)(wb + W_UP1), NUP, DM, E); } PH_END(pb + 0)
        PH_BEGIN(pb + 1) { pg8::EpiResid E{L == 0 ? args->in[0] : X, X, DN_ALPHA, 0.5f, nullptr, nullptr, nullptr}; run_gemm(C, BIG, (const bf16_t*)(wb + W_DN1), DM, DFFP, E); } PH_END(pb + 1)
        PH_BEGIN(pb + 2) ln_phase(C, X, XB, args->in[2] + (size_t)(L * 3 + 0) * DM, args->in[3] + (size_t)(L * 3 + 0) * DM); PH_END(pb + 2)
        PH_BEGIN(pb + 3) { pg8::EpiProjRope E{C.ws, NPROJ}; run_gemm(C, XB, (const bf16_t*)(wb + W_IN), NPROJ, DM, E); } PH_END(pb + 3)
        PH_BEGIN(pb + 4) attn_prep_phase(C, args, L); PH_END(pb + 4)
        PH_BEGIN(pb + 5) cmp_attn_phase(C, L); PH_END(pb + 5)
        PH_BEGIN(pb + 6) attn_phase(C, args, L); PH_END(pb + 6)
        PH_BEGIN(pb + 7) { pg8::EpiResid E{X, X, DN_ALPHA, 1.0f, XB, nullptr, nullptr}; run_gemm(C, MIX, (const bf16_t*)(wb + W_OUT), DM, DM, E); } PH_END(pb + 7)
        PH_BEGIN(pb + 8) ln_phase(C, X, XB, args->in[2] + (size_t)(L * 3 + 1) * DM, args->in[3] + (size_t)(L * 3 + 1) * DM); PH_END(pb + 8)
        PH_BEGIN(pb + 9) { pg8::EpiSwiGLU E{BIG, DFFP}; run_gemm(C, XB, (const bf16_t*)(wb + W_UP2), NUP, DM, E); } PH_END(pb + 9)
        PH_BEGIN(pb + 10) { pg8::EpiResid E{X, X, DN_ALPHA, 0.5f, XB, nullptr, nullptr}; run_gemm(C, BIG, (const bf16_t*)(wb + W_DN2), DM, DFFP, E); } PH_END(pb + 10)
        PH_BEGIN(pb + 11) { ln_phase(C, X, XB, args->in[2] + (size_t)(L * 3 + 2) * DM, args->in[3] + (size_t)(L * 3 + 2) * DM); __syncthreads();
            pg8::EpiBf16 E{BIG, DM}; run_gemm(C, (const bf16_t*)(C.ws + WS_PB) + (size_t)L * MTOK * PLED, (const bf16_t*)(wb + W_PLEP), DM, PLED, E, true); } PH_END(pb + 11)
        PH_BEGIN(pb + 12) { pg8::EpiPle E{XB, X, L == DEPTH - 1 ? (bf16_t*)nullptr : MIX, args->in[22] + (size_t)L * DM, BIG}; run_gemm(C, XB, (const bf16_t*)(wb + W_PLEG), DM, DM, E); } PH_END(pb + 12)
    }
}

#ifndef MK_SPLIT
#define MK_SPLIT 0
#endif
extern "C" void kernel_launch(void* const* d_in, const int* in_sizes, int n_in, void* d_out, int out_size, void* d_ws, size_t ws_size, hipStream_t stream) {
    static int grid = 0;
    if (grid == 0) {
        if (n_in != 24 || out_size != MTOK * DM || ws_size < WS_END) { fprintf(stderr, "kernel_launch: unexpected shapes (n_in %d out %d ws %zu)\n", n_in, out_size, ws_size); grid = -1; return; }
        if (hipFuncSetAttribute((const void*)mega_fwd, hipFuncAttributeMaxDynamicSharedMemorySize, LDS_BYTES) != hipSuccess) { fprintf(stderr, "kernel_launch: hipFuncSetAttribute failed\n"); grid = -1; return; }
        int dev = 0, cus = 0, per_cu = 0; hipGetDevice(&dev); hipDeviceGetAttribute(&cus, hipDeviceAttributeMultiprocessorCount, dev);
        hipOccupancyMaxActiveBlocksPerMultiprocessor(&per_cu, (const void*)mega_fwd, 512, LDS_BYTES);
        if (per_cu < 1) { fprintf(stderr, "kernel_launch: occupancy query says %d blocks/CU\n", per_cu); per_cu = 1; }
        (void)hipGetLastError();
        grid = cus;
    }
    if (grid < 0) return;
    hipMemsetAsync((char*)d_ws + WS_CTL, 0, 1 * MiB, stream);
    Args a{};
    for (int i = 0; i < 24; ++i) a.in[i] = (const float*)d_in[i];
    a.out = (float*)d_out; a.ws = (unsigned char*)d_ws;
#if MK_SPLIT
    for (int p = 0; p < N_PHASES; ++p) { a.ph_lo = p; a.ph_hi = p + 1; hipLaunchKernelGGL(mega_fwd, dim3(grid), dim3(512), LDS_BYTES, stream, a); }
#else
    a.ph_lo = 0; a.ph_hi = N_PHASES;
    void* kargs[] = {&a};
    hipError_t e = hipLaunchCooperativeKernel((const void*)mega_fwd, dim3(grid), dim3(512), kargs, LDS_BYTES, stream);
    if (e != hipSuccess) fprintf(stderr, "cooperative launch failed: %s (grid %d)\n", hipGetErrorString(e), grid);
#endif
}
```

Before: 8.651 ms.

## Keep pre-norm residual in bf16 in place; use ds_swizzle shuffles

```diff
diff --git a/kernel.hip b/kernel.hip
--- a/kernel.hip
+++ b/kernel.hip
@@ -4,6 +4,13 @@
 #include <cstdint>
 #include <cmath>
 namespace cg = cooperative_groups;
+
+__device__ __forceinline__ int lane_here() { int l; asm volatile("v_mbcnt_lo_u32_b32 %0, -1, 0\n\tv_mbcnt_hi_u32_b32 %0, -1, %0" : "=&v"(l)); return l; }
+template <int O> __device__ __forceinline__ int shxi(int v) {
+    if constexpr (O < 32) return __builtin_amdgcn_ds_swizzle(v, (O << 10) | 0x1f);
+    else return __builtin_amdgcn_ds_bpermute((lane_here() ^ O) << 2, v);
+}
+template <int O> __device__ __forceinline__ float shx(float v) { return __builtin_bit_cast(float, shxi<O>(__builtin_bit_cast(int, v))); }
 
 constexpr size_t K_WS_BIG = (size_t)484 << 20, K_WS_TBL = (size_t)1 << 20, K_TB_COS64 = 0, K_TB_SIN64 = 256 * 1024, K_TB_COS32 = 512 * 1024, K_TB_SIN32 = 640 * 1024;
 
@@ -97,11 +104,12 @@
                 *(u32x4*)rowp = w; __builtin_amdgcn_sched_barrier(0); }
     }
 };
-struct EpiResid {
+template <bool FROMBF16> struct EpiResid {
     static constexpr bool PERM = false, AFTER_DRAIN = false;
-    const float* X; float* Y; float alpha, s; const bf16_t* XBs; const float* g; const float* b;
-    const float* ST_unused = nullptr;
+    const float* X; bf16_t* YB; float alpha, s; const bf16_t* XBs;
     __device__ __forceinline__ void operator()(const f32x4 (&acc)[2][2][4][2], const Unit& u, int wr, int wc, int fr, int fq) const {
+        asm volatile("" : "+v"(fr), "+v"(fq));
+        float a_ = alpha, s_ = s; asm volatile("" : "+v"(a_), "+v"(s_));
         const int col0 = u.pn * BM + wc * 32 + 4 * fq;
 #pragma unroll
         for (int ai = 0; ai < 2; ++ai)
@@ -111,9 +119,10 @@
                 for (int bj = 0; bj < 2; ++bj)
 #pragma unroll
                     for (int n = 0; n < 2; ++n) { f32x4 xv;
-                        if (XBs) { const u32x2 pw = *(const u32x2*)(XBs + off + bj * HALF + n * 16); xv[0] = __uint_as_float(pw.x << 16); xv[1] = __uint_as_float(pw.x & 0xffff0000u); xv[2] = __uint_as_float(pw.y << 16); xv[3] = __uint_as_float(pw.y & 0xffff0000u); }
+                        if (FROMBF16) { const u32x2 pw = *(const u32x2*)(XBs + off + bj * HALF + n * 16); xv[0] = __uint_as_float(pw.x << 16); xv[1] = __uint_as_float(pw.x & 0xffff0000u); xv[2] = __uint_as_float(pw.y << 16); xv[3] = __uint_as_float(pw.y & 0xffff0000u); }
                         else xv = *(const f32x4*)(X + off + bj * HALF + n * 16);
-                        *(f32x4*)(Y + off + bj * HALF + n * 16) = xv * alpha + acc[ai][bj][m][n] * s; } }
+                        const f32x4 yv = xv * a_ + acc[ai][bj][m][n] * s_;
+                        u32x2 w; w.x = cvt_pk_bf16(yv[0], yv[1]); w.y = cvt_pk_bf16(yv[2], yv[3]); *(u32x2*)(YB + off + bj * HALF + n * 16) = w; } }
     }
 };
 struct EpiPle {
@@ -304,8 +313,7 @@
 DI float bf2f(bf16_t h) { return __uint_as_float((unsigned)h << 16); }
 DI bf16_t f2bf(float f) { return (bf16_t)(pk2(f, 0.f) & 0xffffu); }
 DI float wave_sum(float v) {
-#pragma unroll
-    for (int o = 1; o < 64; o <<= 1) v += __shfl_xor(v, o);
+    v += shx<1>(v); v += shx<2>(v); v += shx<4>(v); v += shx<8>(v); v += shx<16>(v); v += shx<32>(v);
     return v;
 }
 DI int crow(int i, int hh) { return (i & 3) + 8 * (i >> 2) + 4 * hh; }
@@ -397,23 +405,31 @@
         ((float*)(C.ws + WS_TBL + TB_LAM))[L] = expf(s1) - expf(s2) + li; }
 }
 
-DI void ln_phase(const Ctx& C, const float* X, bf16_t* XB, const float* g, const float* b) {
+DI void ln_phase(const Ctx& C, bf16_t* XB, const float* g, const float* b) {
     const int gw = C.bid * 8 + C.wave, NGW = C.G * 8, lane = C.lane;
     f32x4 gv[4], bv[4];
 #pragma unroll
-    for (int j = 0; j < 4; ++j) { gv[j] = *(const f32x4*)(g + 4 * lane + 256 * j); bv[j] = *(const f32x4*)(b + 4 * lane + 256 * j); }
+    for (int j = 0; j < 4; ++j) { gv[j] = *(const f32x4*)(g + 16 * lane + 4 * j); bv[j] = *(const f32x4*)(b + 16 * lane + 4 * j); }
     for (int m = gw; m < MTOK; m += NGW) {
-        const float* xr = X + (size_t)m * DM + 4 * lane; f32x4 v[4]; float s = 0.f;
-#pragma unroll
-        for (int j = 0; j < 4; ++j) { v[j] = *(const f32x4*)(xr + 256 * j); s += (v[j][0] + v[j][1]) + (v[j][2] + v[j][3]); }
+        u32x4* xr = (u32x4*)(XB + (size_t)m * DM + 16 * lane); const u32x4 r0 = xr[0], r1 = xr[1];
+        f32x4 v[4];
+        v[0][0] = __uint_as_float(r0.x << 16); v[0][1] = __uint_as_float(r0.x & 0xffff0000u); v[0][2] = __uint_as_float(r0.y << 16); v[0][3] = __uint_as_float(r0.y & 0xffff0000u);
+        v[1][0] = __uint_as_float(r0.z << 16); v[1][1] = __uint_as_float(r0.z & 0xffff0000u); v[1][2] = __uint_as_float(r0.w << 16); v[1][3] = __uint_as_float(r0.w & 0xffff0000u);
+        v[2][0] = __uint_as_float(r1.x << 16); v[2][1] = __uint_as_float(r1.x & 0xffff0000u); v[2][2] = __uint_as_float(r1.y << 16); v[2][3] = __uint_as_float(r1.y & 0xffff0000u);
+        v[3][0] = __uint_as_float(r1.z << 16); v[3][1] = __uint_as_float(r1.z & 0xffff0000u); v[3][2] = __uint_as_float(r1.w << 16); v[3][3] = __uint_as_float(r1.w & 0xffff0000u);
+        float s = 0.f;
+#pragma unroll
+        for (int j = 0; j < 4; ++j) s += (v[j][0] + v[j][1]) + (v[j][2] + v[j][3]);
         const float mean = wave_sum(s) * (1.f / DM); float s2 = 0.f;
 #pragma unroll
         for (int j = 0; j < 4; ++j) { v[j] = v[j] - mean; s2 += (v[j][0] * v[j][0] + v[j][1] * v[j][1]) + (v[j][2] * v[j][2] + v[j][3] * v[j][3]); }
         const float rstd = 1.0f / sqrtf(wave_sum(s2) * (1.f / DM) + LN_EPS);
-        bf16_t* xo = XB + (size_t)m * DM + 4 * lane;
-#pragma unroll
-        for (int j = 0; j < 4; ++j) { const f32x4 o = v[j] * rstd * gv[j] + bv[j];
-            u32x2 w; w.x = pk2(o[0], o[1]); w.y = pk2(o[2], o[3]); *(u32x2*)(xo + 256 * j) = w; }
+        f32x4 o[4];
+#pragma unroll
+        for (int j = 0; j < 4; ++j) o[j] = v[j] * rstd * gv[j] + bv[j];
+        u32x4 w0, w1; w0.x = pk2(o[0][0], o[0][1]); w0.y = pk2(o[0][2], o[0][3]); w0.z = pk2(o[1][0], o[1][1]); w0.w = pk2(o[1][2], o[1][3]);
+        w1.x = pk2(o[2][0], o[2][1]); w1.y = pk2(o[2][2], o[2][3]); w1.z = pk2(o[3][0], o[3][1]); w1.w = pk2(o[3][2], o[3][3]);
+        xr[0] = w0; xr[1] = w1;
     }
 }
 #define XLAS __attribute__((address_space(3)))
@@ -548,7 +564,7 @@
         for (int i = 0; i < 32; ++i) { const float x = bf2f(fp[(size_t)i * NPROJ]) + bf; const float ls = fminf(x, 0.f) - log1pf(expf(-fabsf(x))); run += ls; loc[i] = run; }
         float incl = run;
 #pragma unroll
-        for (int o = 1; o < 64; o <<= 1) { const float t = __shfl_up(incl, o); if (lane >= o) incl += t; }
+        for (int o = 1; o < 64; o <<= 1) { const float t = __builtin_bit_cast(float, __builtin_amdgcn_ds_bpermute((lane - o) << 2, __builtin_bit_cast(int, incl))); if (lane >= o) incl += t; }
         const float base = incl - run;
 #pragma unroll
         for (int i = 0; i < 32; ++i) ck[i] = (base + loc[i]) * LOG2E; }
@@ -588,13 +604,13 @@
             for (int kt = 0; kt < 4; ++kt)
 #pragma unroll
                 for (int i = 0; i < 16; ++i) { const bool ok = (32 * kt + (i & 3) + 8 * (i >> 2)) <= climh; p[kt][i] = ok ? p[kt][i] : -INFINITY; mx = fmaxf(mx, p[kt][i]); }
-            mx = fmaxf(mx, __shfl_xor(mx, 32));
+            mx = fmaxf(mx, shx<32>(mx));
             float sum = 0.f; const float off = mx * c1;
 #pragma unroll
             for (int kt = 0; kt < 4; ++kt)
 #pragma unroll
                 for (int i = 0; i < 16; ++i) { const float e = __builtin_amdgcn_exp2f(p[kt][i] * c1 - off); p[kt][i] = e; sum += e; }
-            sum += __shfl_xor(sum, 32);
+            sum += shx<32>(sum);
             const float inv = (tok >= 31) ? 1.0f / sum : 0.f;
 #pragma unroll
             for (int kt = 0; kt < 4; ++kt)
@@ -629,7 +645,7 @@
 #pragma unroll
             for (int kt = 0; kt < 4; ++kt)
 #pragma unroll
-                for (int i = 0; i < 16; ++i) { float v = p[kt][i]; v += __shfl_xor(v, 1); v += __shfl_xor(v, 2); p[kt][i] = v; }
+                for (int i = 0; i < 16; ++i) { float v = p[kt][i]; v += shx<1>(v); v += shx<2>(v); p[kt][i] = v; }
             __builtin_amdgcn_sched_barrier(0);
             if (g == 0) {
 #pragma unroll
@@ -652,7 +668,7 @@
               for (int jj = 0; jj < 4; ++jj) { const int j = 4 * jg + jj; int cnt = 0;
                   for (int j2 = 0; j2 < 32; ++j2) { const float o2 = Sc[tk * 32 + j2]; cnt += (o2 > sc[jj] || (o2 == sc[jj] && j2 < j)) ? 1 : 0; }
                   if (cnt < 16) bits |= 1u << j; }
-              bits |= __shfl_xor(bits, 1); bits |= __shfl_xor(bits, 2); bits |= __shfl_xor(bits, 4);
+              bits |= (unsigned)shxi<1>((int)bits); bits |= (unsigned)shxi<2>((int)bits); bits |= (unsigned)shxi<4>((int)bits);
               if (jg == 0) ((unsigned*)(C.ws + WS_SEL))[(size_t)b * SEQ + t] = bits; }
             LDS_WAIT();
         }
@@ -704,7 +720,7 @@
     for (int kt = 0; kt < 2; ++kt)
 #pragma unroll
         for (int i = 0; i < 16; ++i) mx = fmaxf(mx, p[kt][i]);
-    mx = fmaxf(mx, __shfl_xor(mx, 32));
+    mx = fmaxf(mx, shx<32>(mx));
     const float mn = fmaxf(m, mx);
     float alpha, off, sc;
     if (BIAS) { alpha = __builtin_amdgcn_exp2f(m - mn); off = mn; sc = 1.0f; } else { alpha = __builtin_amdgcn_exp2f((m - mn) * c1); off = mn * c1; sc = c1; }
@@ -807,7 +823,7 @@
             const bf16_t* kb = proj + (size_t)b * SEQ * NPROJ + C_FK + h * 64; const bf16_t* vb = proj + (size_t)b * SEQ * NPROJ + C_FV + h * 64;
             const float* cb = (const float*)(C.ws + WS_CKL) + (size_t)(b * 8 + h) * SEQ;
             flash_pass<true, false, 4, 1>(C, kb, vb, cb, 0, 4 * qb8 + 3, 4 * qb8 + (w >> 1), -1, qf, o, m, l, 0.125f * LOG2E, tok, 0xffffffffu, hh);
-            const float lt = l[0] + __shfl_xor(l[0], 32); const float inv = 1.0f / lt;
+            const float lt = l[0] + shx<32>(l[0]); const float inv = 1.0f / lt;
 #pragma unroll
             for (int dt = 0; dt < 2; ++dt)
 #pragma unroll
@@ -830,13 +846,13 @@
             const bf16_t* kb = proj + (size_t)b * SEQ * NPROJ + C_DK + h * 64; const bf16_t* vb = proj + (size_t)b * SEQ * NPROJ + C_DV + h * 64;
             flash_pass<false, false, 2, 2>(C, kb, vb, nullptr, 0, 4 * qb8 + 3, 4 * qb8 + (w >> 1), -1, qf, o, m, l, 0.17677669529f * LOG2E, tok, 0xffffffffu, hh);
             const float lam = ((const float*)(C.ws + WS_TBL + TB_LAM))[L]; const float li = 0.8f - 0.6f * expf(-0.3f * (float)L);
-            const float i0 = 1.0f / (l[0] + __shfl_xor(l[0], 32)), i1 = lam / (l[1] + __shfl_xor(l[1], 32));
+            const float i0 = 1.0f / (l[0] + shx<32>(l[0])), i1 = lam / (l[1] + shx<32>(l[1]));
             float ss = 0.f;
 #pragma unroll
             for (int dt = 0; dt < 2; ++dt)
 #pragma unroll
                 for (int i = 0; i < 16; ++i) { const float v = o[0][dt][i] * i0 - o[1][dt][i] * i1; o[0][dt][i] = v; ss += v * v; }
-            ss += __shfl_xor(ss, 32);
+            ss += shx<32>(ss);
             const float rms = (1.0f / sqrtf(ss * (1.0f / 64.0f) + LN_EPS)) * (1.0f - li);
             const float* sg = a->in[19] + L * 64;
 #pragma unroll
@@ -859,7 +875,7 @@
 #pragma unroll
                 for (int i = 0; i < 16; ++i) o[0][dt][i] = 0.f;
             flash_pass<false, true, 4, 1>(C, pb + 128, pb + 192, nullptr, 0, qb, qb, -1, qf, o, m, l, 0.125f * LOG2E, tok, sel, hh);
-            { const float g1 = 1.0f / (1.0f + __expf(-bf2f(proj[mrow * NPROJ + C_NG + g * 3 + 1]))); const float inv = g1 / (l[0] + __shfl_xor(l[0], 32));
+            { const float g1 = 1.0f / (1.0f + __expf(-bf2f(proj[mrow * NPROJ + C_NG + g * 3 + 1]))); const float inv = g1 / (l[0] + shx<32>(l[0]));
               const float* oc = (const float*)(C.ws + WS_OCMP) + mrow * 256 + g * 64;
 #pragma unroll
               for (int dt = 0; dt < 2; ++dt)
@@ -870,7 +886,7 @@
             m[0] = -1e30f; l[0] = 0.f;
             const int jlo = qb >= 8 ? qb - 8 : 0;
             flash_pass<false, false, 4, 1>(C, pb + 256, pb + 320, nullptr, jlo, qb, qb, qb >= 8 ? qb - 8 : -1, qf, o, m, l, 0.125f * LOG2E, tok, 0xffffffffu, hh);
-            { const float g2 = 1.0f / (1.0f + __expf(-bf2f(proj[mrow * NPROJ + C_NG + g * 3 + 2]))); const float inv = g2 / (l[0] + __shfl_xor(l[0], 32));
+            { const float g2 = 1.0f / (1.0f + __expf(-bf2f(proj[mrow * NPROJ + C_NG + g * 3 + 2]))); const float inv = g2 / (l[0] + shx<32>(l[0]));
 #pragma unroll
               for (int dt = 0; dt < 2; ++dt)
 #pragma unroll
@@ -892,7 +908,7 @@
 __global__ void __launch_bounds__(512, 2) mega_fwd(Args args_k) {
     const ARGP ap0 = (ARGP)__builtin_amdgcn_kernarg_segment_ptr();
     extern __shared__ __attribute__((aligned(16))) unsigned char lds_raw[];
-    Ctx C; const int wave_s = __builtin_amdgcn_readfirstlane((int)threadIdx.x >> 6); C.wave = wave_s; C.lane = 0; C.tid = 0; C.bid = blockIdx.x; C.G = gridDim.x;
+    Ctx C0; Ctx& C = C0; const int wave_s = __builtin_amdgcn_readfirstlane((int)threadIdx.x >> 6); C.wave = wave_s; C.lane = 0; C.tid = 0; C.bid = blockIdx.x; C.G = gridDim.x;
     C.ws = args_k.ws; C.lds = (LAS unsigned char*)lds_raw;
     cg::grid_group grid = cg::this_grid();
 #define BST ((volatile LAS unsigned*)(C.lds + 131072 + 256))
@@ -902,24 +918,24 @@
     const int lo = args_k.ph_lo, hi = args_k.ph_hi;
     float* X = args_k.out;
     bf16_t* XB = (bf16_t*)(C.ws + WS_XB); bf16_t* BIG = (bf16_t*)(C.ws + WS_BIG); bf16_t* MIX = (bf16_t*)(C.ws + WS_MIX);
-#define PH_BEGIN(k) if (lo <= (k) && (k) < hi) { ARGP args = ap0; asm volatile("" : "+s"(args)); { int l_ = (int)__builtin_amdgcn_mbcnt_hi(~0u, __builtin_amdgcn_mbcnt_lo(~0u, 0u)); asm volatile("" : "+v"(l_)); C.lane = l_; C.tid = wave_s * 64 + l_; }
+#define PH_BEGIN(k) if (lo <= (k) && (k) < hi) { ARGP args = ap0; asm volatile("" : "+s"(args)); Ctx C = C0; { int l_ = (int)__builtin_amdgcn_mbcnt_hi(~0u, __builtin_amdgcn_mbcnt_lo(~0u, 0u)); asm volatile("" : "+v"(l_)); C.lane = l_; C.tid = wave_s * 64 + l_; int b_ = blockIdx.x, g_ = gridDim.x; asm volatile("" : "+s"(b_), "+s"(g_)); C.bid = b_; C.G = g_; }
 #define PH_END(k) asm volatile("s_waitcnt vmcnt(0)" ::: "memory"); if ((k) + 1 < hi) { if ((k) == 0) grid.sync(); else { XcdBarrier xb_; xb_.bar = (unsigned*)(C.ws + WS_CTL) + 4096; xb_.x = xb_xcc_id(); xb_.st = BST; xcd_barrier(xb_); } } }
     PH_BEGIN(0) prep_phase(C, args); PH_END(0)
     for (int L = 0; L < DEPTH; ++L) {
         const int pb = 1 + 13 * L;
         unsigned char* wb = C.ws + WS_W + (size_t)L * W_LAYER;
         PH_BEGIN(pb + 0) { pg8::EpiSwiGLU E{BIG, DFFP}; run_gemm(C, L == 0 ? XB : MIX, (const bf16_t*)(wb + W_UP1), NUP, DM, E); } PH_END(pb + 0)
-        PH_BEGIN(pb + 1) { pg8::EpiResid E{L == 0 ? args->in[0] : X, X, DN_ALPHA, 0.5f, nullptr, nullptr, nullptr}; run_gemm(C, BIG, (const bf16_t*)(wb + W_DN1), DM, DFFP, E); } PH_END(pb + 1)
-        PH_BEGIN(pb + 2) ln_phase(C, X, XB, args->in[2] + (size_t)(L * 3 + 0) * DM, args->in[3] + (size_t)(L * 3 + 0) * DM); PH_END(pb + 2)
+        PH_BEGIN(pb + 1) { pg8::EpiResid<false> E{L == 0 ? args->in[0] : X, XB, DN_ALPHA, 0.5f, nullptr}; run_gemm(C, BIG, (const bf16_t*)(wb + W_DN1), DM, DFFP, E); } PH_END(pb + 1)
+        PH_BEGIN(pb + 2) ln_phase(C, XB, args->in[2] + (size_t)(L * 3 + 0) * DM, args->in[3] + (size_t)(L * 3 + 0) * DM); PH_END(pb + 2)
         PH_BEGIN(pb + 3) { pg8::EpiProjRope E{C.ws, NPROJ}; run_gemm(C, XB, (const bf16_t*)(wb + W_IN), NPROJ, DM, E); } PH_END(pb + 3)
         PH_BEGIN(pb + 4) attn_prep_phase(C, args, L); PH_END(pb + 4)
         PH_BEGIN(pb + 5) cmp_attn_phase(C, L); PH_END(pb + 5)
         PH_BEGIN(pb + 6) attn_phase(C, args, L); PH_END(pb + 6)
-        PH_BEGIN(pb + 7) { pg8::EpiResid E{X, X, DN_ALPHA, 1.0f, XB, nullptr, nullptr}; run_gemm(C, MIX, (const bf16_t*)(wb + W_OUT), DM, DM, E); } PH_END(pb + 7)
-        PH_BEGIN(pb + 8) ln_phase(C, X, XB, args->in[2] + (size_t)(L * 3 + 1) * DM, args->in[3] + (size_t)(L * 3 + 1) * DM); PH_END(pb + 8)
+        PH_BEGIN(pb + 7) { pg8::EpiResid<true> E{nullptr, XB, DN_ALPHA, 1.0f, XB}; run_gemm(C, MIX, (const bf16_t*)(wb + W_OUT), DM, DM, E); } PH_END(pb + 7)
+        PH_BEGIN(pb + 8) ln_phase(C, XB, args->in[2] + (size_t)(L * 3 + 1) * DM, args->in[3] + (size_t)(L * 3 + 1) * DM); PH_END(pb + 8)
         PH_BEGIN(pb + 9) { pg8::EpiSwiGLU E{BIG, DFFP}; run_gemm(C, XB, (const bf16_t*)(wb + W_UP2), NUP, DM, E); } PH_END(pb + 9)
-        PH_BEGIN(pb + 10) { pg8::EpiResid E{X, X, DN_ALPHA, 0.5f, XB, nullptr, nullptr}; run_gemm(C, BIG, (const bf16_t*)(wb + W_DN2), DM, DFFP, E); } PH_END(pb + 10)
-        PH_BEGIN(pb + 11) { ln_phase(C, X, XB, args->in[2] + (size_t)(L * 3 + 2) * DM, args->in[3] + (size_t)(L * 3 + 2) * DM); __syncthreads();
+        PH_BEGIN(pb + 10) { pg8::EpiResid<true> E{nullptr, XB, DN_ALPHA, 0.5f, XB}; run_gemm(C, BIG, (const bf16_t*)(wb + W_DN2), DM, DFFP, E); } PH_END(pb + 10)
+        PH_BEGIN(pb + 11) { ln_phase(C, XB, args->in[2] + (size_t)(L * 3 + 2) * DM, args->in[3] + (size_t)(L * 3 + 2) * DM); __syncthreads();
             pg8::EpiBf16 E{BIG, DM}; run_gemm(C, (const bf16_t*)(C.ws + WS_PB) + (size_t)L * MTOK * PLED, (const bf16_t*)(wb + W_PLEP), DM, PLED, E, true); } PH_END(pb + 11)
         PH_BEGIN(pb + 12) { pg8::EpiPle E{XB, X, L == DEPTH - 1 ? (bf16_t*)nullptr : MIX, args->in[22] + (size_t)L * DM, BIG}; run_gemm(C, XB, (const bf16_t*)(wb + W_PLEG), DM, DM, E); } PH_END(pb + 12)
     }
```

Result: faster. 8.259 ms (-4.5%).
